# Performance work log

Hardware: AMD Instinct MI355X
Metric: run time of the kernel (lower is better)

## Reference

```python
"""Hybrid streaming-encoder block (DEPTH layers, chunk-causal with CHUNK = 64).

Each layer has two sandwich-normalised sub-layers on one shared residual stream:
  1. Parallel head-group mixer (Hymba style). One combined input projection of
     RMSNorm(x) is split column-wise into
       group A (16 heads x 128): q | k | v | SiLU gate  -> chunked attention over
         the own chunk + 8 previous chunks (gathered 9-chunk key band), with a
         learned per-head bias indexed by clipped relative distance;
       group B (4 channel groups x 512): pool input | SiLU gate -> multi-scale
         causal trailing mean pooling (windows 2/4/8/16, cumulative-sum form)
         minus the token, per-group linear map, learned per-channel scale.
     Gated group outputs are concatenated into one output projection, then
     post-RMSNorm, then added to the residual.
  2. Cross-attention (4 heads) from RMSNorm(x) into RMSNorm(mem), post-RMSNorm,
     residual add.
Inputs: x (BATCH, SEQ, D_MODEL), mem (BATCH, 256, D_MODEL), per-layer weights
stacked on a leading DEPTH axis. Output: (BATCH, SEQ, D_MODEL).
"""
import jax, jax.numpy as jnp
from jax import lax

D_MODEL = 4096
BATCH = 4
SEQ = 2048
DEPTH = 1

CHUNK = 64
N_LEFT_CHUNKS = 8
BAND = N_LEFT_CHUNKS + 1
A_WIDTH = D_MODEL // 2
A_HEAD_DIM = 128
A_HEADS = A_WIDTH // A_HEAD_DIM
REL_MAX = 128
REL_SIZE = REL_MAX + CHUNK
B_WIDTH = D_MODEL - A_WIDTH
POOL_WINDOWS = (2, 4, 8, 16)
B_GROUPS = len(POOL_WINDOWS)
B_GROUP_DIM = B_WIDTH // B_GROUPS
MIX_WIDTH = A_WIDTH + B_WIDTH
IN_COLS = 4 * A_WIDTH + 2 * B_WIDTH
XA_HEADS = 4
XA_HEAD_DIM = D_MODEL // 16
XA_WIDTH = XA_HEADS * XA_HEAD_DIM
N_MEM = 256
EPS = 1e-6
NEG_INF = -1e30


def rmsnorm(x, g):
    xf = x.astype(jnp.float32)
    y = xf * lax.rsqrt(jnp.mean(xf * xf, axis=-1, keepdims=True) + EPS)
    return (y * g.astype(jnp.float32)).astype(x.dtype)


def chunked_rel_attention(q, k, v, rel_bias):
    b, s, h, dh = q.shape
    nc = s // CHUNK
    qc = (q * (dh ** -0.5)).reshape(b, nc, CHUNK, h, dh)
    pad = ((0, 0), (N_LEFT_CHUNKS * CHUNK, 0), (0, 0), (0, 0))
    kp = jnp.pad(k, pad).reshape(b, nc + N_LEFT_CHUNKS, CHUNK, h, dh)
    vp = jnp.pad(v, pad).reshape(b, nc + N_LEFT_CHUNKS, CHUNK, h, dh)
    band_idx = jnp.arange(nc)[:, None] + jnp.arange(BAND)[None, :]
    kb = kp[:, band_idx].reshape(b, nc, BAND * CHUNK, h, dh)
    vb = vp[:, band_idx].reshape(b, nc, BAND * CHUNK, h, dh)
    scores = jnp.einsum('bcqhd,bckhd->bchqk', qc, kb).astype(jnp.float32)
    qi = jnp.arange(CHUNK)[:, None]
    kj = jnp.arange(BAND * CHUNK)[None, :]
    dist = qi + N_LEFT_CHUNKS * CHUNK - kj
    rel_idx = jnp.clip(dist, -(CHUNK - 1), REL_MAX) + (CHUNK - 1)
    bias = rel_bias[:, rel_idx].astype(jnp.float32)
    key_chunk = jnp.arange(nc)[:, None] + jnp.repeat(jnp.arange(BAND), CHUNK)[None, :] - N_LEFT_CHUNKS
    valid = (key_chunk >= 0)[None, :, None, None, :]
    scores = jnp.where(valid, scores + bias[None, None], NEG_INF)
    probs = jax.nn.softmax(scores, axis=-1).astype(v.dtype)
    out = jnp.einsum('bchqk,bckhd->bcqhd', probs, vb)
    return out.reshape(b, s, h * dh)


def multiscale_pool(u, w_pool, pool_scale):
    b, s, c = u.shape
    uf = u.astype(jnp.float32)
    cs = jnp.pad(jnp.cumsum(uf, axis=1), ((0, 0), (1, 0), (0, 0)))
    t = jnp.arange(s)
    groups = []
    for gi, w in enumerate(POOL_WINDOWS):
        lo, hi = gi * B_GROUP_DIM, (gi + 1) * B_GROUP_DIM
        start = jnp.maximum(t + 1 - w, 0)
        count = (t + 1 - start).astype(jnp.float32)
        mean = (cs[:, 1:, lo:hi] - cs[:, start, lo:hi]) / count[None, :, None]
        groups.append(mean - uf[:, :, lo:hi])
    d = jnp.stack(groups, axis=2).astype(u.dtype)
    y = jnp.einsum('bsgi,gio->bsgo', d, w_pool).reshape(b, s, c)
    return y * pool_scale


def mixer_sublayer(x, g_pre, w_in, rel_bias, w_pool, pool_scale, w_out, g_post):
    b, s, _ = x.shape
    h = rmsnorm(x, g_pre)
    proj = h @ w_in
    q, k, v, gate_a, u_b, gate_b = jnp.split(
        proj, [A_WIDTH, 2 * A_WIDTH, 3 * A_WIDTH, 4 * A_WIDTH, 4 * A_WIDTH + B_WIDTH], axis=-1)
    shp = (b, s, A_HEADS, A_HEAD_DIM)
    att = chunked_rel_attention(q.reshape(shp), k.reshape(shp), v.reshape(shp), rel_bias)
    y_a = att * jax.nn.silu(gate_a)
    y_b = multiscale_pool(u_b, w_pool, pool_scale) * jax.nn.silu(gate_b)
    y = jnp.concatenate([y_a, y_b], axis=-1) @ w_out
    return x + rmsnorm(y, g_post)


def memory_xattn_sublayer(x, m, g_pre, w_xq, w_xk, w_xv, w_xo, g_post):
    b, s, _ = x.shape
    h = rmsnorm(x, g_pre)
    q = (h @ w_xq).reshape(b, s, XA_HEADS, XA_HEAD_DIM) * (XA_HEAD_DIM ** -0.5)
    k = (m @ w_xk).reshape(b, m.shape[1], XA_HEADS, XA_HEAD_DIM)
    v = (m @ w_xv).reshape(b, m.shape[1], XA_HEADS, XA_HEAD_DIM)
    scores = jnp.einsum('bshd,bmhd->bhsm', q, k).astype(jnp.float32)
    probs = jax.nn.softmax(scores, axis=-1).astype(v.dtype)
    out = jnp.einsum('bhsm,bmhd->bshd', probs, v).reshape(b, s, XA_WIDTH)
    return x + rmsnorm(out @ w_xo, g_post)


def setup_inputs(seed: int = 0) -> dict:
    key = jax.random.key(seed)
    ks = jax.random.split(key, 18)
    f32 = jnp.float32

    def nrm(k, shape, scale):
        return jax.random.normal(k, shape, f32) * scale

    def gain(k, shape):
        return 1.0 + 0.05 * jax.random.normal(k, shape, f32)

    return {
        "x": nrm(ks[0], (BATCH, SEQ, D_MODEL), 1.0),
        "mem": nrm(ks[1], (BATCH, N_MEM, D_MODEL), 1.0),
        "g_mix_pre": gain(ks[2], (DEPTH, D_MODEL)),
        "w_in": nrm(ks[3], (DEPTH, D_MODEL, IN_COLS), D_MODEL ** -0.5),
        "rel_bias": nrm(ks[4], (DEPTH, A_HEADS, REL_SIZE), 0.5),
        "w_pool": nrm(ks[5], (DEPTH, B_GROUPS, B_GROUP_DIM, B_GROUP_DIM), B_GROUP_DIM ** -0.5),
        "pool_scale": gain(ks[6], (DEPTH, B_WIDTH)),
        "w_out": nrm(ks[7], (DEPTH, MIX_WIDTH, D_MODEL), MIX_WIDTH ** -0.5),
        "g_mix_post": gain(ks[8], (DEPTH, D_MODEL)),
        "g_xa_pre": gain(ks[9], (DEPTH, D_MODEL)),
        "g_mem": gain(ks[10], (DEPTH, D_MODEL)),
        "w_xq": nrm(ks[11], (DEPTH, D_MODEL, XA_WIDTH), D_MODEL ** -0.5),
        "w_xk": nrm(ks[12], (DEPTH, D_MODEL, XA_WIDTH), D_MODEL ** -0.5),
        "w_xv": nrm(ks[13], (DEPTH, D_MODEL, XA_WIDTH), D_MODEL ** -0.5),
        "w_xo": nrm(ks[14], (DEPTH, XA_WIDTH, D_MODEL), XA_WIDTH ** -0.5),
        "g_xa_post": gain(ks[15], (DEPTH, D_MODEL)),
    }


def reference(x, mem, g_mix_pre, w_in, rel_bias, w_pool, pool_scale, w_out, g_mix_post,
              g_xa_pre, g_mem, w_xq, w_xk, w_xv, w_xo, g_xa_post):
    for layer in range(DEPTH):
        x = mixer_sublayer(x, g_mix_pre[layer], w_in[layer], rel_bias[layer], w_pool[layer],
                           pool_scale[layer], w_out[layer], g_mix_post[layer])
        m = rmsnorm(mem, g_mem[layer])
        x = memory_xattn_sublayer(x, m, g_xa_pre[layer], w_xq[layer], w_xk[layer], w_xv[layer],
                                  w_xo[layer], g_xa_post[layer])
    return x
```

## Files before the change

kernel.hip:

```cpp
#include <hip/hip_runtime.h>
#include <cstdio>
#include <cstdint>
#define LAS __attribute__((address_space(3)))
typedef unsigned short bf16_t;
typedef short bf16x8 __attribute__((ext_vector_type(8)));
typedef float f32x4 __attribute__((ext_vector_type(4)));
typedef unsigned u32x4 __attribute__((ext_vector_type(4)));
typedef float f32x16 __attribute__((ext_vector_type(16)));
namespace pg8 {
constexpr int BM = 256, BK = 64, HALF = 128, HTB = HALF * BK * 2  , STAGE_BYTES = 8 * HTB;

__host__ __device__ __forceinline__ int lds_byte(int r, int c) { const int st = (r >> 4) * 2 + (c >> 5), rr = r & 15, cc = c & 31, ob = rr * 64 + cc * 2; return st * 1024 + (ob ^ (((ob >> 9) & 1) << 5)); }
__host__ __device__ __forceinline__ void stage_rc(int b, int& R, int& C) { const int st = b / 1024, sb = b % 1024, swz = sb ^ (((sb >> 9) & 1) << 5); R = (st >> 1) * 16 + swz / 64; C = (st & 1) * 32 + (swz % 64) / 2; }
__host__ __device__ __forceinline__ int perm_slot(int perm, int rho) {
    const int n = rho >> 4, i = rho & 15;
    if (perm == 1) return 8 * (i >> 2) + 4 * n + (i & 3);
    if (perm == 2) return 16 * (i >> 3) + 8 * n + 4 * ((i >> 2) & 1) + (i & 3);
    return rho;
}
struct Unit { const char* A; const char* B; int pm, pn, kind, perm; };
struct Geom { int K, lda, ldb; };

__device__ __forceinline__ unsigned cvt_pk_bf16(float lo, float hi) { unsigned r; asm volatile("v_cvt_pk_bf16_f32 %0, %1, %2" : "=v"(r) : "v"(lo), "v"(hi)); return r; }

template <class Epi, class Sched>
__device__ __forceinline__ void gemm_phase(LAS unsigned char* lds, const Geom g, const Sched& S, const Epi& E) {
    int tid_ = threadIdx.x; asm volatile("" : "+v"(tid_));
    const int tid = tid_, wid = __builtin_amdgcn_readfirstlane(tid >> 6), lane = tid & 63, wr = wid >> 2, wc = wid & 3, fr = lane & 15, fq = lane >> 4;
    const int K = g.K, nt = K / BK;
    int sR[2], sC[2];
#pragma unroll
    for (int i = 0; i < 2; ++i) stage_rc(tid * 16 + i * 8192, sR[i], sC[i]);
    unsigned voffA[2];
#pragma unroll
    for (int i = 0; i < 2; ++i) voffA[i] = (unsigned)(sR[i] * g.lda + sC[i]) * 2u;
#define PG8_SET_VOFFB(dst, prm) do { _Pragma("unroll") for (int _i = 0; _i < 2; ++_i) { const int _R = sR[_i]; const int _Rb = (_R & ~31) + perm_slot((prm), _R & 31); (dst)[_i] = (unsigned)(_Rb * g.ldb + sC[_i]) * 2u; } } while (0)
    const size_t kstep = (size_t)(BK * 2);
    const size_t hstepA = (size_t)HALF * g.lda * 2, hstepB = (size_t)HALF * g.ldb * 2;
    const unsigned ldsw = (unsigned)wid * 1024u;
    const int aoff = lds_byte(wr * 64 + fr, fq * 8), boff = lds_byte(wc * 32 + fr, fq * 8);
#define PG8_SA(b, h) (((b) * 2 + (h)) * HTB)
#define PG8_SB(b, h) ((4 + (b) * 2 + (h)) * HTB)
#define PG8_STAGE(bufoff, gbase, voff) do { _Pragma("unroll") for (int _i = 0; _i < 2; ++_i) \
        __builtin_amdgcn_global_load_lds((const unsigned*)((const char*)(gbase) + (voff)[_i]), (LAS unsigned*)(lds + (bufoff) + ldsw + _i * 8192), 16, 0, 0); } while (0)
#define PG8_LDA(dst, b, h) do { _Pragma("unroll") for (int m = 0; m < 4; ++m) _Pragma("unroll") for (int k = 0; k < 2; ++k) dst[m][k] = *(const LAS bf16x8*)(lds + PG8_SA(b, h) + aoff + m * 2048 + k * 1024); } while (0)
#define PG8_LDB(dst, b, h) do { _Pragma("unroll") for (int n = 0; n < 2; ++n) _Pragma("unroll") for (int k = 0; k < 2; ++k) dst[n][k] = *(const LAS bf16x8*)(lds + PG8_SB(b, h) + boff + n * 2048 + k * 1024); } while (0)
#define PG8_MMA(ai, bj, At, Bt) do { __builtin_amdgcn_s_setprio(1); _Pragma("unroll") for (int m = 0; m < 4; ++m) _Pragma("unroll") for (int n = 0; n < 2; ++n) _Pragma("unroll") for (int k = 0; k < 2; ++k) \
        acc[ai][bj][m][n] = __builtin_amdgcn_mfma_f32_16x16x32_bf16(Bt[n][k], At[m][k], acc[ai][bj][m][n], 0, 0, 0); __builtin_amdgcn_s_setprio(0); } while (0)
#define PG8_WAIT_V(n) asm volatile("s_waitcnt vmcnt(" #n ")" ::: "memory")
#define PG8_WAIT_L(n) asm volatile("s_waitcnt lgkmcnt(" #n ")" ::: "memory")
#define PG8_BAR __builtin_amdgcn_s_barrier()
#define PG8_SCHED __builtin_amdgcn_sched_barrier(0)
    Unit cur, nxt; int ui = 0;
    if (!S.next(0, cur)) return;
    f32x4 acc[2][2][4][2];
#pragma unroll
    for (int a = 0; a < 2; ++a)
#pragma unroll
        for (int b = 0; b < 2; ++b)
#pragma unroll
            for (int m = 0; m < 4; ++m)
#pragma unroll
                for (int n = 0; n < 2; ++n) acc[a][b][m][n] = (f32x4){0.f, 0.f, 0.f, 0.f};
    bf16x8 At[4][2], B0[2][2], B1[2][2];
    unsigned vBc[2], vBn[2];
    PG8_SET_VOFFB(vBc, cur.perm);
    const char* cA = cur.A; const char* cB = cur.B;
    PG8_STAGE(PG8_SB(0, 0), cB, vBc); PG8_STAGE(PG8_SB(0, 1), cB + hstepB, vBc); PG8_STAGE(PG8_SA(0, 0), cA, voffA); PG8_STAGE(PG8_SA(0, 1), cA + hstepA, voffA);
    if (wr == 1) PG8_BAR;
    PG8_WAIT_V(2); PG8_BAR;
    PG8_STAGE(PG8_SB(1, 0), cB + kstep, vBc); PG8_STAGE(PG8_SA(1, 0), cA + kstep, voffA); PG8_STAGE(PG8_SB(1, 1), cB + hstepB + kstep, vBc);
    PG8_WAIT_V(6); PG8_BAR;
    for (;;) {
        const bool has_next = S.next(ui + 1, nxt);
        const char* nA = has_next ? nxt.A : cA; const char* nB = has_next ? nxt.B : cB;
        if (has_next) { PG8_SET_VOFFB(vBn, nxt.perm); } else { vBn[0] = vBc[0]; vBn[1] = vBc[1]; }
        for (int t = 0; t < nt; t += 2) {
            const bool last = (t == nt - 2);
            const char* a1 = cA + (size_t)(t + 1) * kstep;
            const char* a2 = last ? nA : cA + (size_t)(t + 2) * kstep; const char* b2 = last ? nB : cB + (size_t)(t + 2) * kstep;
            const char* a3 = a2 + kstep; const char* b3 = b2 + kstep;
            unsigned vB2[2]; vB2[0] = last ? vBn[0] : vBc[0]; vB2[1] = last ? vBn[1] : vBc[1];
            PG8_LDB(B0, 0, 0); PG8_LDB(B1, 0, 1); PG8_SCHED; PG8_LDA(At, 0, 0); PG8_STAGE(PG8_SA(1, 1), a1 + hstepA, voffA);
            PG8_WAIT_V(8); PG8_WAIT_L(0); PG8_BAR; PG8_MMA(0, 0, At, B0); PG8_MMA(0, 1, At, B1); PG8_BAR; PG8_SCHED;
            PG8_LDA(At, 0, 1); PG8_STAGE(PG8_SB(0, 0), b2, vB2); PG8_STAGE(PG8_SB(0, 1), b2 + hstepB, vB2); PG8_STAGE(PG8_SA(0, 0), a2, voffA);
            PG8_WAIT_V(8); PG8_WAIT_L(0); PG8_BAR; PG8_MMA(1, 0, At, B0); PG8_MMA(1, 1, At, B1); PG8_BAR; PG8_SCHED;
            PG8_LDB(B0, 1, 0); PG8_LDB(B1, 1, 1); PG8_SCHED; PG8_LDA(At, 1, 0); PG8_STAGE(PG8_SA(0, 1), a2 + hstepA, voffA);
            PG8_WAIT_V(8); PG8_WAIT_L(0); PG8_BAR; PG8_MMA(0, 0, At, B0); PG8_MMA(0, 1, At, B1); PG8_BAR; PG8_SCHED;
            PG8_LDA(At, 1, 1); PG8_STAGE(PG8_SB(1, 0), b3, vB2); PG8_STAGE(PG8_SB(1, 1), b3 + hstepB, vB2); PG8_STAGE(PG8_SA(1, 0), a3, voffA);
            PG8_WAIT_V(8); PG8_WAIT_L(0); PG8_BAR; PG8_MMA(1, 0, At, B0); PG8_MMA(1, 1, At, B1); PG8_BAR; PG8_SCHED;
        }
        if (wr == 0) PG8_BAR;
        E(acc, cur, wr, wc, fr, fq);
        if (!has_next) break;
#pragma unroll
        for (int a = 0; a < 2; ++a)
#pragma unroll
            for (int b = 0; b < 2; ++b)
#pragma unroll
                for (int m = 0; m < 4; ++m)
#pragma unroll
                    for (int n = 0; n < 2; ++n) acc[a][b][m][n] = (f32x4){0.f, 0.f, 0.f, 0.f};
        cur = nxt; cA = nA; cB = nB; vBc[0] = vBn[0]; vBc[1] = vBn[1]; ++ui;
        if (wr == 1) PG8_BAR;
    }
    PG8_WAIT_V(0);
    PG8_BAR;
#undef PG8_SET_VOFFB
#undef PG8_SA
#undef PG8_SB
#undef PG8_STAGE
#undef PG8_LDA
#undef PG8_LDB
#undef PG8_MMA
#undef PG8_WAIT_V
#undef PG8_WAIT_L
#undef PG8_BAR
#undef PG8_SCHED
}
}

constexpr int D_MODEL = 4096, BATCH = 4, SEQ = 2048, NTOK = BATCH * SEQ;
constexpr int CHUNK = 64, NCHUNK = SEQ / CHUNK, A_WIDTH = 2048, A_HD = 128, A_HEADS = 16, REL_SIZE = 192;
constexpr int B_WIDTH = 2048, B_GROUPS = 4, B_GD = 512, IN_COLS = 12288;
constexpr int XA_HEADS = 4, XA_HD = 256, XA_WIDTH = 1024, N_MEM = 256, NMTOK = BATCH * N_MEM;
constexpr float EPS = 1e-6f;
constexpr int COL_Q = 0, COL_K = 2048, COL_V = 4096, COL_GA = 6144, COL_U = 8192, COL_GB = 10240;
constexpr int NWAVES = 8;
#ifndef PROBE_MASK
#define PROBE_MASK 0
#endif

constexpr size_t MiB = 1u << 20;
constexpr size_t WS_CTL = 0, CTL_ZERO_BYTES = 192 * 1024;
constexpr size_t WS_WINT = 2 * MiB, WS_WOUTT = 98 * MiB, WS_WXQT = 130 * MiB, WS_WXKT = 138 * MiB, WS_WXVT = 146 * MiB, WS_WXOT = 154 * MiB, WS_WPT = 162 * MiB;
constexpr size_t WS_H = 164 * MiB, WS_MN = 228 * MiB, WS_QS = 236 * MiB, WS_KF = 268 * MiB, WS_VF = 300 * MiB, WS_GA = 332 * MiB, WS_U = 364 * MiB, WS_GB = 396 * MiB, WS_YCAT = 428 * MiB, WS_Y = 492 * MiB, WS_X1 = 620 * MiB, WS_END = 748 * MiB;
constexpr size_t WS_DSCR = WS_Y;
constexpr size_t WS_QP = 300 * MiB, WS_KXF = 364 * MiB, WS_VXF = 366 * MiB, WS_O = 368 * MiB, WS_XS = WS_H;
constexpr int CW_BAR = 4096;
constexpr int CW_RSS1 = 8192, CW_RSS2 = 16384, CW_RSS3 = 24576;
constexpr int CW_CNT1 = 32768, CW_CNT3 = 36864;
constexpr int CW_FD = 45312;
constexpr int CW_F3 = 43520, CW_FKV = 44544;
constexpr int CW_F5 = 40960, CW_F6 = 43008;

constexpr int RING_OFF = 0, RING_BYTES = 131072;
constexpr int LDSCTL_OFF = RING_BYTES, MISC_OFF = LDSCTL_OFF + 320, BIAS_OFF = RING_BYTES + 2048, XCH_OFF = RING_BYTES + 8192;
constexpr int LDS_BYTES = 163840;

__device__ __forceinline__ float bflo(unsigned w) { return __uint_as_float(w << 16); }
__device__ __forceinline__ float bfhi(unsigned w) { return __uint_as_float(w & 0xffff0000u); }
__device__ __forceinline__ unsigned pk2(float lo, float hi) { unsigned r; asm volatile("v_cvt_pk_bf16_f32 %0, %1, %2" : "=v"(r) : "v"(lo), "v"(hi)); return r; }
__device__ __forceinline__ float wave_sum_f(float v) {
#pragma unroll
    for (int o = 32; o > 0; o >>= 1) v += __shfl_xor(v, o);
    return v;
}
#define LDS_WAIT() asm volatile("s_waitcnt lgkmcnt(0)" ::: "memory")
__device__ __forceinline__ void store16_wt(void* p, u32x4 v) { asm volatile("global_store_dwordx4 %0, %1, off sc1\n\ts_nop 1" :: "v"(p), "v"(v) : "memory"); }
__device__ __forceinline__ void store8_wt(void* p, unsigned long long v) { asm volatile("global_store_dwordx2 %0, %1, off sc1\n\ts_nop 1" :: "v"(p), "v"(v) : "memory"); }
__device__ __forceinline__ int launder_i(int v) { asm volatile("" : "+v"(v)); return v; }

#define XB_TMO      128
#define XB_XCNT(j)  (256  + 64 * (j))
#define XB_XSUB(j)  (1280 + 64 * (j))
#define XB_XGEN(j)  (2304 + 64 * (j))
#define XB_TOP      3328
#define XB_TOPGEN   3392
#define XCD_BAR_WORDS 3456
#define XB_SPIN_CAP (1u << 18)
__device__ __forceinline__ unsigned xb_ld(unsigned* p)              { return __hip_atomic_load(p, __ATOMIC_RELAXED, __HIP_MEMORY_SCOPE_AGENT); }
__device__ __forceinline__ unsigned xb_add(unsigned* p, unsigned v) { return __hip_atomic_fetch_add(p, v, __ATOMIC_RELAXED, __HIP_MEMORY_SCOPE_AGENT); }
__device__ __forceinline__ unsigned xb_xcc_id() { return (unsigned)__builtin_amdgcn_s_getreg((3 << 11) | 20) & 0xFu; }
#define XB_SPIN(cond, bar) do { unsigned _sp = 0; while (cond) { __builtin_amdgcn_s_sleep(1); \
    if ((++_sp & 255u) == 0u) { if (xb_ld(&(bar)[XB_TMO])) break; if (_sp > XB_SPIN_CAP) { atomicAdd(&(bar)[XB_TMO], 1u); break; } } } } while (0)
struct XcdBarrier { unsigned* bar; unsigned x; volatile LAS unsigned* st; };
__device__ __forceinline__ XcdBarrier xcd_barrier_post(unsigned* bar, volatile LAS unsigned* st) {
    XcdBarrier b; b.bar = bar; b.x = xb_xcc_id(); b.st = st;
    if (threadIdx.x == 0) (void)xb_add(&bar[XB_XCNT(b.x)], 1u);
    return b;
}
__device__ __forceinline__ void xcd_barrier_complete(unsigned* bar, unsigned x, unsigned& nloc, unsigned& nx) {
    const unsigned G = gridDim.x * gridDim.y * gridDim.z;
    unsigned sum, cnt, mine, sp = 0u;
    for (;;) {
        sum = 0u; cnt = 0u; mine = 0u;
#pragma unroll
        for (unsigned j = 0; j < 16; ++j) { const unsigned c = xb_ld(&bar[XB_XCNT(j)]); sum += c; cnt += (c > 0u) ? 1u : 0u; mine = (j == x) ? c : mine; }
        if (sum == G) break;
        __builtin_amdgcn_s_sleep(1);
        if ((++sp & 255u) == 0u) { if (xb_ld(&bar[XB_TMO])) break; if (sp > XB_SPIN_CAP) { atomicAdd(&bar[XB_TMO], 1u); break; } }
    }
    nloc = mine > 0u ? mine : 1u; nx = cnt > 0u ? cnt : 1u;
}
__device__ __forceinline__ void xcd_barrier(const XcdBarrier& b) {
    asm volatile("s_waitcnt vmcnt(0)" ::: "memory");
    __syncthreads();
    if (threadIdx.x == 0) {
        unsigned* bar = b.bar;
        __builtin_amdgcn_s_waitcnt(0);
        unsigned nloc = b.st[0], nx = b.st[1];
        if (nloc == 0u) { xcd_barrier_complete(bar, b.x, nloc, nx); b.st[0] = nloc; b.st[1] = nx; }
        const unsigned old = xb_add(&bar[XB_XSUB(b.x)], 1u);
        const unsigned gen = old / nloc;
        if (old + 1u == (gen + 1u) * nloc) {
            __builtin_amdgcn_fence(__ATOMIC_RELEASE, "agent");
            asm volatile("s_waitcnt vmcnt(0)" ::: "memory");
            const unsigned og = xb_add(&bar[XB_TOP], 1u);
            const unsigned tg = og / nx;
            if (og + 1u == (tg + 1u) * nx) xb_add(&bar[XB_TOPGEN], 1u);
            else XB_SPIN(xb_ld(&bar[XB_TOPGEN]) == tg, bar);
            __builtin_amdgcn_fence(__ATOMIC_ACQUIRE, "agent");
            xb_add(&bar[XB_XGEN(b.x)], 1u);
            asm volatile("s_waitcnt vmcnt(0)" ::: "memory");
        } else {
            XB_SPIN(xb_ld(&bar[XB_XGEN(b.x)]) == gen, bar);
            __builtin_amdgcn_fence(__ATOMIC_ACQUIRE, "agent");
            asm volatile("s_waitcnt vmcnt(0)" ::: "memory");
        }
    }
    __syncthreads();
}

__device__ __forceinline__ void handoff_signal(unsigned* f) {
    asm volatile("s_waitcnt vmcnt(0)" ::: "memory");
    __syncthreads();
    if (threadIdx.x == 0) (void)xb_add(f, 1u);
}
__device__ __forceinline__ void handoff_wait(unsigned* f, unsigned target, unsigned* bar) {
    if (threadIdx.x == 0) { XB_SPIN(xb_ld(f) < target, bar); __builtin_amdgcn_fence(__ATOMIC_ACQUIRE, "agent"); asm volatile("s_waitcnt vmcnt(0)" ::: "memory"); }
    __syncthreads();
}

struct Order2 { int pm, pn; };
struct StaticOrder {
    int nM, nN, nwg, G, c;
    __device__ void init(int M, int N, int G_, int c_) { nM = M / 256; nN = N / 256; nwg = nM * nN; G = G_; c = c_; }
    __device__ bool next(int i, Order2& u) const {
        const long L = (long)i * G + c; if (L >= nwg) return false;
        int wgid = (int)L; { const int q = nwg / 8, r = nwg % 8, xcd = wgid % 8, off = wgid / 8; wgid = (xcd < r ? xcd * (q + 1) : r * (q + 1) + (xcd - r) * q) + off; }
        const int nig = 8 * nN, gid = wgid / nig, fm = gid * 8, gsz = (nM - fm) < 8 ? (nM - fm) : 8;
        u.pm = fm + ((wgid % nig) % gsz); u.pn = (wgid % nig) / gsz; return true;
    }
};
struct PanelSched {
    const char* A; const char* B; size_t a_tile, b_tile; int G, c, perm;
    __device__ __forceinline__ bool next(int i, pg8::Unit& u) const {
        if (i >= 2 || G != 256) return false;
        const int x = c & 7, j = c >> 3, pm = 16 * i + 4 * (x >> 1) + (j >> 3), pn = 8 * (x & 1) + (j & 7);
        u.A = A + (size_t)pm * a_tile; u.B = B + (size_t)pn * b_tile; u.pm = pm; u.pn = pn; u.kind = 0; u.perm = perm; return true;
    }
};
struct PoolSched {
    const bf16_t* Dscr; const bf16_t* WpT; int G, c;
    __device__ __forceinline__ bool next(int i, pg8::Unit& u) const {
        const int L = i * G + c; if (L >= 256) return false;
        const int g = L >> 6, pn = (L >> 5) & 1, pm = L & 31;
        u.A = (const char*)(Dscr + (size_t)(g * 32 + pm) * 256 * B_GD); u.B = (const char*)(WpT + ((size_t)g * B_GD + pn * 256) * B_GD);
        u.pm = pm; u.pn = pn; u.kind = g; u.perm = 1; return true;
    }
};
struct EpiPool {
    const float* pool_scale; const bf16_t* GB; bf16_t* YCAT;
    __device__ __forceinline__ void operator()(const f32x4 (&acc)[2][2][4][2], const pg8::Unit& u, int wr, int wc, int fr, int fq) const {
        const int row0 = u.pm * 256 + wr * 64 + fr, col0 = u.kind * B_GD + u.pn * 256 + wc * 32 + 8 * fq;
        f32x4 sc[2][2];
#pragma unroll
        for (int bj = 0; bj < 2; ++bj) { sc[bj][0] = *(const f32x4*)(pool_scale + col0 + bj * 128); sc[bj][1] = *(const f32x4*)(pool_scale + col0 + bj * 128 + 4); }
#pragma unroll
        for (int ai = 0; ai < 2; ++ai) {
            u32x4 grs[4][2];
#pragma unroll
            for (int m = 0; m < 4; ++m)
#pragma unroll
                for (int bj = 0; bj < 2; ++bj) grs[m][bj] = *(const u32x4*)(GB + (size_t)(row0 + ai * 128 + m * 16) * B_WIDTH + col0 + bj * 128);
#pragma unroll
            for (int m = 0; m < 4; ++m) { const size_t row = (size_t)(row0 + ai * 128 + m * 16);
#pragma unroll
                for (int bj = 0; bj < 2; ++bj) { const u32x4 gr = grs[m][bj];
                    const f32x4 v0 = acc[ai][bj][m][0] * sc[bj][0], v1 = acc[ai][bj][m][1] * sc[bj][1];
                    u32x4 w; w.x = pg8::cvt_pk_bf16(v0[0] * bflo(gr.x), v0[1] * bfhi(gr.x)); w.y = pg8::cvt_pk_bf16(v0[2] * bflo(gr.y), v0[3] * bfhi(gr.y));
                    w.z = pg8::cvt_pk_bf16(v1[0] * bflo(gr.z), v1[1] * bfhi(gr.z)); w.w = pg8::cvt_pk_bf16(v1[2] * bflo(gr.w), v1[3] * bfhi(gr.w));
                    *(u32x4*)(YCAT + row * D_MODEL + A_WIDTH + col0 + bj * 128) = w; } } }
    }
};
struct XkvSched {
    const bf16_t* Mn; const bf16_t* WxkvT; int G, c;
    __device__ __forceinline__ bool next(int i, pg8::Unit& u) const {
        const int L = i * G + c; if (L >= 256) return false;
        const int ks = L & 7, pn = (L >> 3) & 7, pm = L >> 6;
        const char* mrows = (const char*)(Mn + (size_t)pm * 256 * D_MODEL + ks * 512); const char* wrows = (const char*)(WxkvT + (size_t)pn * 256 * D_MODEL + ks * 512);
        if (pn < 4) { u.A = mrows; u.B = wrows; u.perm = 1; } else { u.A = wrows; u.B = mrows; u.perm = 0; }
        u.pm = pm; u.pn = pn; u.kind = ks; return true;
    }
};
__device__ __forceinline__ size_t kxf_index(int b, int hd, int kb16, int ks) { return ((((size_t)(b * XA_HEADS + hd) * 16 + kb16) * 8 + ks) * 64) * 8; }
__device__ __forceinline__ size_t vxf_index(int b, int hd, int kstep, int db) { return ((((size_t)(b * XA_HEADS + hd) * 8 + kstep) * 16 + db) * 64) * 8; }
constexpr size_t XF_ELEMS = (size_t)BATCH * XA_HEADS * 16 * 8 * 64 * 8;
struct XkvEpi {
    bf16_t* XS;
    __device__ __forceinline__ void operator()(const f32x4 (&acc)[2][2][4][2], const pg8::Unit& u, int wr, int wc, int fr, int fq) const {
        bf16_t* slab = XS + (size_t)u.kind * (2 * XF_ELEMS);
        if (u.pn < 4) {
#pragma unroll
            for (int ai = 0; ai < 2; ++ai)
#pragma unroll
                for (int m = 0; m < 4; ++m) { const int tok = u.pm * 256 + ai * 128 + wr * 64 + m * 16 + fr, b = tok >> 8, key = tok & 255;
#pragma unroll
                    for (int bj = 0; bj < 2; ++bj) { const int dcol = bj * 128 + wc * 32;
                        bf16_t* p = slab + kxf_index(b, u.pn, key >> 4, dcol >> 5) + ((key & 15) + 16 * fq) * 8;
                        const f32x4 v0 = acc[ai][bj][m][0], v1 = acc[ai][bj][m][1];
                        u32x4 w; w.x = pg8::cvt_pk_bf16(v0[0], v0[1]); w.y = pg8::cvt_pk_bf16(v0[2], v0[3]); w.z = pg8::cvt_pk_bf16(v1[0], v1[1]); w.w = pg8::cvt_pk_bf16(v1[2], v1[3]);
                        *(u32x4*)p = w; } }
        } else {
#pragma unroll
            for (int ai = 0; ai < 2; ++ai)
#pragma unroll
                for (int m = 0; m < 4; ++m) { const int d = ai * 128 + wr * 64 + m * 16 + fr;
#pragma unroll
                    for (int bj = 0; bj < 2; ++bj) { const int tok0 = u.pm * 256 + bj * 128 + wc * 32, b = tok0 >> 8, kstep = (tok0 & 255) >> 5;
                        bf16_t* p = slab + XF_ELEMS + vxf_index(b, u.pn - 4, kstep, d >> 4) + ((d & 15) + 16 * fq) * 8;
                        const f32x4 v0 = acc[ai][bj][m][0], v1 = acc[ai][bj][m][1];
                        u32x4 w; w.x = pg8::cvt_pk_bf16(v0[0], v0[1]); w.y = pg8::cvt_pk_bf16(v0[2], v0[3]); w.z = pg8::cvt_pk_bf16(v1[0], v1[1]); w.w = pg8::cvt_pk_bf16(v1[2], v1[3]);
                        *(u32x4*)p = w; } }
        }
    }
};
struct QSplitSched {
    const bf16_t* H2; const bf16_t* WxqT; int G, c;
    __device__ __forceinline__ bool next(int i, pg8::Unit& u) const {
        const int L = i * G + c; if (L >= 256) return false;
        const int x = L & 7, j = L >> 3, pm = 4 * x + (j >> 3), pn = (j >> 1) & 3, ks = j & 1;
        u.A = (const char*)(H2 + (size_t)pm * 256 * D_MODEL + ks * 2048); u.B = (const char*)(WxqT + (size_t)pn * 256 * D_MODEL + ks * 2048);
        u.pm = pm; u.pn = pn; u.kind = ks; u.perm = 1; return true;
    }
};
__device__ __forceinline__ void panel_rowss_exchange(const float (&ps)[2][4], float (&tot)[2][4], float* rss, unsigned* cnt, int pm, int wr, int wc, int fr, int fq, LAS float* xl) {
    LAS float* P = xl; LAS float* T = xl + 1024;
    const int wid = wr * 4 + wc, lane = fq * 16 + fr, tid = wid * 64 + lane, rloc = wr * 64 + fr;
    if (fq == 0) {
#pragma unroll
        for (int ai = 0; ai < 2; ++ai)
#pragma unroll
            for (int m = 0; m < 4; ++m) P[wc * 256 + rloc + ai * 128 + m * 16] = ps[ai][m];
    }
    asm volatile("s_waitcnt lgkmcnt(0)" ::: "memory"); __builtin_amdgcn_s_barrier(); asm volatile("" ::: "memory");
    if (tid < 256) atomicAdd(rss + pm * 256 + tid, (P[tid] + P[256 + tid]) + (P[512 + tid] + P[768 + tid]));
    asm volatile("s_waitcnt vmcnt(0) lgkmcnt(0)" ::: "memory"); __builtin_amdgcn_s_barrier(); asm volatile("" ::: "memory");
    if (wid == 0) {
        unsigned* c = cnt + 64 * pm;
        if (lane == 0) __hip_atomic_fetch_add(c, 1u, __ATOMIC_RELAXED, __HIP_MEMORY_SCOPE_AGENT);
        for (unsigned spin = 0; spin < (1u << 22); ++spin) {
            if ((unsigned)__builtin_amdgcn_readfirstlane(__hip_atomic_load(c, __ATOMIC_RELAXED, __HIP_MEMORY_SCOPE_AGENT)) >= 16u) break;
            __builtin_amdgcn_s_sleep(2);
        }
#pragma unroll
        for (int i = 0; i < 4; ++i) T[lane + 64 * i] = __hip_atomic_load(rss + pm * 256 + lane + 64 * i, __ATOMIC_RELAXED, __HIP_MEMORY_SCOPE_AGENT);
    }
    asm volatile("s_waitcnt vmcnt(0) lgkmcnt(0)" ::: "memory"); __builtin_amdgcn_s_barrier(); asm volatile("" ::: "memory");
#pragma unroll
    for (int ai = 0; ai < 2; ++ai)
#pragma unroll
        for (int m = 0; m < 4; ++m) tot[ai][m] = T[rloc + ai * 128 + m * 16];
}
struct EpiOut {
    float* out; const bf16_t* X1b; const float* g; float* rss; unsigned* cnt; LAS float* xl;
    __device__ __forceinline__ void operator()(const f32x4 (&acc)[2][2][4][2], const pg8::Unit& u, int wr, int wc, int fr, int fq) const {
        float ps[2][4], tot[2][4];
#pragma unroll
        for (int ai = 0; ai < 2; ++ai)
#pragma unroll
            for (int m = 0; m < 4; ++m) { float s = 0.f;
#pragma unroll
                for (int bj = 0; bj < 2; ++bj)
#pragma unroll
                    for (int n = 0; n < 2; ++n) { const f32x4 v = acc[ai][bj][m][n]; s += (v[0] * v[0] + v[1] * v[1]) + (v[2] * v[2] + v[3] * v[3]); }
                s += __shfl_xor(s, 16); s += __shfl_xor(s, 32); ps[ai][m] = s; }
        const int row0 = u.pm * 256 + wr * 64 + fr, col0 = u.pn * 256 + wc * 32 + 4 * fq;
        f32x4 gv[2][2]; unsigned long long xpre[4][2][2];
#pragma unroll
        for (int bj = 0; bj < 2; ++bj)
#pragma unroll
            for (int n = 0; n < 2; ++n) gv[bj][n] = *(const f32x4*)(g + col0 + bj * 128 + n * 16);
#pragma unroll
        for (int m = 0; m < 4; ++m)
#pragma unroll
            for (int bj = 0; bj < 2; ++bj)
#pragma unroll
                for (int n = 0; n < 2; ++n) xpre[m][bj][n] = *(const unsigned long long*)(X1b + (size_t)(row0 + m * 16) * D_MODEL + col0 + bj * 128 + n * 16);
        panel_rowss_exchange(ps, tot, rss, cnt, u.pm, wr, wc, fr, fq, xl);
#pragma unroll
        for (int ai = 0; ai < 2; ++ai) {
            unsigned long long xr[4][2][2];
#pragma unroll
            for (int m = 0; m < 4; ++m)
#pragma unroll
                for (int bj = 0; bj < 2; ++bj)
#pragma unroll
                    for (int n = 0; n < 2; ++n) xr[m][bj][n] = (ai == 0) ? xpre[m][bj][n] : *(const unsigned long long*)(X1b + (size_t)(row0 + ai * 128 + m * 16) * D_MODEL + col0 + bj * 128 + n * 16);
#pragma unroll
            for (int m = 0; m < 4; ++m) { const float rs = rsqrtf(tot[ai][m] * (1.f / D_MODEL) + EPS); float* rowp = out + (size_t)(row0 + ai * 128 + m * 16) * D_MODEL + col0;
#pragma unroll
                for (int bj = 0; bj < 2; ++bj)
#pragma unroll
                    for (int n = 0; n < 2; ++n) { const unsigned lo = (unsigned)xr[m][bj][n], hi = (unsigned)(xr[m][bj][n] >> 32); const f32x4 a = acc[ai][bj][m][n], gg = gv[bj][n];
                        f32x4 o; o[0] = bflo(lo) + a[0] * rs * gg[0]; o[1] = bfhi(lo) + a[1] * rs * gg[1]; o[2] = bflo(hi) + a[2] * rs * gg[2]; o[3] = bfhi(hi) + a[3] * rs * gg[3];
                        *(f32x4*)(rowp + bj * 128 + n * 16) = o; } }
        }
    }
};
struct EpiX1 {
    const float* x; const float* g; bf16_t* X1b; float* rss1; unsigned* cnt1; float* rss2; LAS float* xl; unsigned* f3;
    __device__ __forceinline__ void operator()(const f32x4 (&acc)[2][2][4][2], const pg8::Unit& u, int wr, int wc, int fr, int fq) const {
        float ps[2][4], tot[2][4];
#pragma unroll
        for (int ai = 0; ai < 2; ++ai)
#pragma unroll
            for (int m = 0; m < 4; ++m) { float s = 0.f;
#pragma unroll
                for (int bj = 0; bj < 2; ++bj)
#pragma unroll
                    for (int n = 0; n < 2; ++n) { const f32x4 v = acc[ai][bj][m][n]; s += (v[0] * v[0] + v[1] * v[1]) + (v[2] * v[2] + v[3] * v[3]); }
                s += __shfl_xor(s, 16); s += __shfl_xor(s, 32); ps[ai][m] = s; }
        const int row0 = u.pm * 256 + wr * 64 + fr, col0 = u.pn * 256 + wc * 32 + 8 * fq;
        f32x4 gv[2][2], xpre[4][2];
#pragma unroll
        for (int bj = 0; bj < 2; ++bj) { gv[bj][0] = *(const f32x4*)(g + col0 + bj * 128); gv[bj][1] = *(const f32x4*)(g + col0 + bj * 128 + 4); }
#pragma unroll
        for (int m = 0; m < 4; ++m) { const float* xp = x + (size_t)(row0 + m * 16) * D_MODEL + col0; xpre[m][0] = *(const f32x4*)xp; xpre[m][1] = *(const f32x4*)(xp + 4); }
        panel_rowss_exchange(ps, tot, rss1, cnt1, u.pm, wr, wc, fr, fq, xl);
        float s2[2][4];
#pragma unroll
        for (int ai = 0; ai < 2; ++ai)
#pragma unroll
            for (int m = 0; m < 4; ++m) s2[ai][m] = 0.f;
#pragma unroll
        for (int ai = 0; ai < 2; ++ai)
#pragma unroll
            for (int bj = 0; bj < 2; ++bj) {
                f32x4 xa[4][2];
#pragma unroll
                for (int m = 0; m < 4; ++m) { if (ai == 0 && bj == 0) { xa[m][0] = xpre[m][0]; xa[m][1] = xpre[m][1]; }
                    else { const float* xp = x + (size_t)(row0 + ai * 128 + m * 16) * D_MODEL + col0 + bj * 128; xa[m][0] = *(const f32x4*)xp; xa[m][1] = *(const f32x4*)(xp + 4); } }
#pragma unroll
                for (int m = 0; m < 4; ++m) { const float rs = rsqrtf(tot[ai][m] * (1.f / D_MODEL) + EPS);
                    const f32x4 v0 = xa[m][0] + acc[ai][bj][m][0] * rs * gv[bj][0], v1 = xa[m][1] + acc[ai][bj][m][1] * rs * gv[bj][1];
                    s2[ai][m] += ((v0[0] * v0[0] + v0[1] * v0[1]) + (v0[2] * v0[2] + v0[3] * v0[3])) + ((v1[0] * v1[0] + v1[1] * v1[1]) + (v1[2] * v1[2] + v1[3] * v1[3]));
                    u32x4 w; w.x = pg8::cvt_pk_bf16(v0[0], v0[1]); w.y = pg8::cvt_pk_bf16(v0[2], v0[3]); w.z = pg8::cvt_pk_bf16(v1[0], v1[1]); w.w = pg8::cvt_pk_bf16(v1[2], v1[3]);
                    store16_wt(X1b + (size_t)(row0 + ai * 128 + m * 16) * D_MODEL + col0 + bj * 128, w); }
            }
#pragma unroll
        for (int ai = 0; ai < 2; ++ai)
#pragma unroll
            for (int m = 0; m < 4; ++m) { float s = s2[ai][m]; s += __shfl_xor(s, 16); s += __shfl_xor(s, 32); if (fq == 0) atomicAdd(rss2 + row0 + ai * 128 + m * 16, s); }
        handoff_signal(f3 + (u.pm * 2 + (u.pn >> 3)) * 16);
    }
};
struct EpiBf16 {
    bf16_t* O; size_t kstride; int ldc;
    __device__ __forceinline__ void operator()(const f32x4 (&acc)[2][2][4][2], const pg8::Unit& u, int wr, int wc, int fr, int fq) const {
        const int row0 = u.pm * 256 + wr * 64 + fr, col0 = u.pn * 256 + wc * 32 + 8 * fq;
        bf16_t* Ob = O + (size_t)u.kind * kstride;
#pragma unroll
        for (int ai = 0; ai < 2; ++ai)
#pragma unroll
            for (int m = 0; m < 4; ++m) { bf16_t* rowp = Ob + (size_t)(row0 + ai * 128 + m * 16) * ldc + col0;
#pragma unroll
                for (int bj = 0; bj < 2; ++bj) { const f32x4 v0 = acc[ai][bj][m][0], v1 = acc[ai][bj][m][1];
                    u32x4 w; w.x = pg8::cvt_pk_bf16(v0[0], v0[1]); w.y = pg8::cvt_pk_bf16(v0[2], v0[3]); w.z = pg8::cvt_pk_bf16(v1[0], v1[1]); w.w = pg8::cvt_pk_bf16(v1[2], v1[3]);
                    *(u32x4*)(rowp + bj * 128) = w; } }
    }
};

struct EpiBf16WT {
    bf16_t* O; size_t kstride; int ldc;
    __device__ __forceinline__ void operator()(const f32x4 (&acc)[2][2][4][2], const pg8::Unit& u, int wr, int wc, int fr, int fq) const {
        const int row0 = u.pm * 256 + wr * 64 + fr, col0 = u.pn * 256 + wc * 32 + 8 * fq;
        bf16_t* Ob = O + (size_t)u.kind * kstride;
#pragma unroll
        for (int ai = 0; ai < 2; ++ai)
#pragma unroll
            for (int m = 0; m < 4; ++m) { bf16_t* rowp = Ob + (size_t)(row0 + ai * 128 + m * 16) * ldc + col0;
#pragma unroll
                for (int bj = 0; bj < 2; ++bj) { const f32x4 v0 = acc[ai][bj][m][0], v1 = acc[ai][bj][m][1];
                    u32x4 w; w.x = pg8::cvt_pk_bf16(v0[0], v0[1]); w.y = pg8::cvt_pk_bf16(v0[2], v0[3]); w.z = pg8::cvt_pk_bf16(v1[0], v1[1]); w.w = pg8::cvt_pk_bf16(v1[2], v1[3]);
                    store16_wt(rowp + bj * 128, w); } }
    }
};

struct ProjSched {
    const bf16_t* H; const bf16_t* WinT; StaticOrder so;
    __device__ __forceinline__ bool next(int i, pg8::Unit& u) const {
        Order2 o; if (!so.next(i, o)) return false;
        const int sg_ = o.pn >> 3, seg = (sg_ == 0) ? 4 : (sg_ == 1) ? 0 : (sg_ == 2) ? 1 : (sg_ == 3) ? 5 : (sg_ == 4) ? 3 : 2, cp = o.pn & 7; o.pn = seg * 8 + cp;
        if (seg == 2) { u.A = (const char*)(WinT + (size_t)(COL_V + cp * 256) * D_MODEL); u.B = (const char*)(H + (size_t)o.pm * 256 * D_MODEL); u.pm = cp; u.pn = o.pm; u.kind = 2; u.perm = 2; }
        else { u.A = (const char*)(H + (size_t)o.pm * 256 * D_MODEL); u.B = (const char*)(WinT + (size_t)o.pn * 256 * D_MODEL); u.pm = o.pm; u.pn = cp; u.kind = seg; u.perm = 1; }
        return true;
    }
};
constexpr float QSCALE = 0.08838834764831845f * 1.4426950408889634f;
__device__ __forceinline__ float silu_fast(float x) { return x * __builtin_amdgcn_rcpf(1.f + __builtin_amdgcn_exp2f(-1.4426950408889634f * x)); }
__device__ __forceinline__ size_t kf_index(int b, int h, int kb, int st, int hh, int r) { return ((((size_t)(b * A_HEADS + h) * 64 + kb) * 8 + st) * 64 + hh * 32 + r) * 8; }
__device__ __forceinline__ size_t vf_index(int b, int h, int kb, int s, int db, int hh, int dl) { return (((((size_t)(b * A_HEADS + h) * 64 + kb) * 2 + s) * 4 + db) * 64 + hh * 32 + dl) * 8; }
struct EpiProj {
    bf16_t *Qs, *Kf, *Vf, *GA, *U, *GB;
    __device__ __forceinline__ void operator()(const f32x4 (&acc)[2][2][4][2], const pg8::Unit& u, int wr, int wc, int fr, int fq) const {
        bf16_t* base; int roff[2][4], coff[2];
        if (u.kind == 1) {
            base = Kf;
#pragma unroll
            for (int ai = 0; ai < 2; ++ai)
#pragma unroll
                for (int m = 0; m < 4; ++m) { const int tok = u.pm * 256 + ai * 128 + wr * 64 + m * 16 + fr; roff[ai][m] = ((tok >> 11) * A_HEADS * 64 + ((tok & 2047) >> 5)) * 4096 + (tok & 31) * 8; }
#pragma unroll
            for (int bj = 0; bj < 2; ++bj) coff[bj] = (2 * u.pn + bj) * 64 * 4096 + (2 * wc + (fq >> 1)) * 512 + (fq & 1) * 256;
        } else if (u.kind == 2) {
            base = Vf;
#pragma unroll
            for (int ai = 0; ai < 2; ++ai)
#pragma unroll
                for (int m = 0; m < 4; ++m) { const int vcol = u.pm * 256 + ai * 128 + wr * 64 + m * 16 + fr, d = vcol & 127; roff[ai][m] = (vcol >> 7) * 64 * 4096 + (d >> 5) * 512 + (d & 31) * 8; }
#pragma unroll
            for (int bj = 0; bj < 2; ++bj) { const int tok0 = u.pn * 256 + bj * 128 + wc * 32; coff[bj] = ((tok0 >> 11) * A_HEADS * 64 + ((tok0 & 2047) >> 5)) * 4096 + (fq >> 1) * 2048 + (fq & 1) * 256; }
        } else {
            base = u.kind == 0 ? Qs : (u.kind == 3 ? GA : (u.kind == 4 ? U : GB));
#pragma unroll
            for (int ai = 0; ai < 2; ++ai)
#pragma unroll
                for (int m = 0; m < 4; ++m) roff[ai][m] = (u.pm * 256 + ai * 128 + wr * 64 + m * 16 + fr) * A_WIDTH;
#pragma unroll
            for (int bj = 0; bj < 2; ++bj) coff[bj] = u.pn * 256 + wc * 32 + 8 * fq + bj * 128;
        }
        const bool act = (u.kind == 3) || (u.kind == 5); const float sc = (u.kind == 0) ? QSCALE : 1.f;
#pragma unroll
        for (int ai = 0; ai < 2; ++ai)
#pragma unroll
            for (int m = 0; m < 4; ++m)
#pragma unroll
                for (int bj = 0; bj < 2; ++bj) { f32x4 v0 = acc[ai][bj][m][0], v1 = acc[ai][bj][m][1];
                    if (act) {
#pragma unroll
                        for (int e = 0; e < 4; ++e) { v0[e] = silu_fast(v0[e]); v1[e] = silu_fast(v1[e]); } }
                    v0 = v0 * sc; v1 = v1 * sc;
                    u32x4 w; w.x = pg8::cvt_pk_bf16(v0[0], v0[1]); w.y = pg8::cvt_pk_bf16(v0[2], v0[3]); w.z = pg8::cvt_pk_bf16(v1[0], v1[1]); w.w = pg8::cvt_pk_bf16(v1[2], v1[3]);
                    *(u32x4*)(base + (size_t)(unsigned)(roff[ai][m] + coff[bj])) = w; }
    }
};

template <int W> __device__ __forceinline__ void pool_dtile_w(const bf16_t* up, bf16_t* dp, int tp0, int nchunk) {
    constexpr int NR = W - 1 + 8;
    const float iw = 1.f / (float)W;
#pragma unroll 1
    for (int c = 0; c < nchunk; ++c) {
        u32x4 r[NR];
        const int tpc = tp0 + 8 * c;
#pragma unroll
        for (int i = 0; i < NR; ++i) { int rel = 8 * c + i - (W - 1); rel = rel < -tp0 ? -tp0 : rel; r[i] = *(const u32x4*)(up + (ptrdiff_t)rel * B_WIDTH); }
#pragma unroll
        for (int i = 0; i < W - 1; ++i) { const bool ok = (tpc + i - (W - 1)) >= 0; r[i].x = ok ? r[i].x : 0u; r[i].y = ok ? r[i].y : 0u; r[i].z = ok ? r[i].z : 0u; r[i].w = ok ? r[i].w : 0u; }
        float sm[8];
#pragma unroll
        for (int e = 0; e < 8; ++e) sm[e] = 0.f;
#define POOL_ACC(raw_, sgn_) do { sm[0] += sgn_ bflo(raw_.x); sm[1] += sgn_ bfhi(raw_.x); sm[2] += sgn_ bflo(raw_.y); sm[3] += sgn_ bfhi(raw_.y); sm[4] += sgn_ bflo(raw_.z); sm[5] += sgn_ bfhi(raw_.z); sm[6] += sgn_ bflo(raw_.w); sm[7] += sgn_ bfhi(raw_.w); } while (0)
#pragma unroll
        for (int i = 0; i < W - 1; ++i) POOL_ACC(r[i], +);
#pragma unroll
        for (int k = 0; k < 8; ++k) {
            const u32x4 cur = r[W - 1 + k]; POOL_ACC(cur, +);
            if (k > 0) POOL_ACC(r[k - 1], -);
            const int tp = tpc + k; const float ic = (tp + 1 >= W) ? iw : 1.f / (float)(tp + 1);
            u32x4 o; o.x = pk2(sm[0] * ic - bflo(cur.x), sm[1] * ic - bfhi(cur.x)); o.y = pk2(sm[2] * ic - bflo(cur.y), sm[3] * ic - bfhi(cur.y));
            o.z = pk2(sm[4] * ic - bflo(cur.z), sm[5] * ic - bfhi(cur.z)); o.w = pk2(sm[6] * ic - bflo(cur.w), sm[7] * ic - bfhi(cur.w));
            store16_wt(dp + (size_t)(8 * c + k) * B_GD, o);
        }
#undef POOL_ACC
    }
}

struct Frame {
    LAS unsigned char* lds;
    int tid, lane, wave, G, gw, NGW;
};

__device__ __forceinline__ void p0_transpose_item(const float* W, int K, int N, bf16_t* WT, LAS float* scr, int item, int lane, const float* kscale = nullptr) {
    const int nblk = N / 32, kb = item / nblk, nb = item % nblk, k0 = 64 * kb, n0 = 32 * nb;
    f32x4 ld[8];
#pragma unroll
    for (int i = 0; i < 8; ++i) ld[i] = __builtin_nontemporal_load((const f32x4*)(W + (size_t)(k0 + 8 * i + (lane >> 3)) * N + n0 + 4 * (lane & 7)));
#pragma unroll
    for (int i = 0; i < 8; ++i) { LAS float* d = scr + (8 * i + (lane >> 3)) * 33 + 4 * (lane & 7); d[0] = ld[i][0]; d[1] = ld[i][1]; d[2] = ld[i][2]; d[3] = ld[i][3]; }
    LDS_WAIT(); asm volatile("" ::: "memory");
    const int c = lane & 7;
    f32x4 k0s = {1.f, 1.f, 1.f, 1.f}, k1s = {1.f, 1.f, 1.f, 1.f};
    if (kscale) { k0s = *(const f32x4*)(kscale + k0 + 8 * c); k1s = *(const f32x4*)(kscale + k0 + 8 * c + 4); }
#pragma unroll
    for (int j = 0; j < 4; ++j) { const int n = (lane >> 3) + 8 * j; const LAS float* s = scr + (8 * c) * 33 + n;
        u32x4 o; o.x = pk2(s[0 * 33] * k0s[0], s[1 * 33] * k0s[1]); o.y = pk2(s[2 * 33] * k0s[2], s[3 * 33] * k0s[3]); o.z = pk2(s[4 * 33] * k1s[0], s[5 * 33] * k1s[1]); o.w = pk2(s[6 * 33] * k1s[2], s[7 * 33] * k1s[3]);
        *(u32x4*)(WT + (size_t)(n0 + n) * K + k0 + 8 * c) = o; }
    LDS_WAIT(); asm volatile("" ::: "memory");
}
template <int NR> __device__ __forceinline__ void rms_rows_to_bf16(const float* const (&xrow)[NR], const LAS f32x4* g, bf16_t* const (&orow)[NR], int lane) {
    f32x4 v[NR][16];
#pragma unroll
    for (int r = 0; r < NR; ++r)
#pragma unroll
        for (int j = 0; j < 16; ++j) v[r][j] = __builtin_nontemporal_load((const f32x4*)xrow[r] + lane + 64 * j);
#pragma unroll
    for (int r = 0; r < NR; ++r) { float s = 0.f;
#pragma unroll
        for (int j = 0; j < 16; ++j) s += (v[r][j].x * v[r][j].x + v[r][j].y * v[r][j].y) + (v[r][j].z * v[r][j].z + v[r][j].w * v[r][j].w);
        const float rs = rsqrtf(wave_sum_f(s) * (1.f / D_MODEL) + EPS);
        unsigned long long* o8 = (unsigned long long*)orow[r] + lane;
#pragma unroll
        for (int j = 0; j < 16; ++j) { const f32x4 gg = g[lane + 64 * j];
            o8[64 * j] = (unsigned long long)pk2(v[r][j].x * rs * gg.x, v[r][j].y * rs * gg.y) | ((unsigned long long)pk2(v[r][j].z * rs * gg.z, v[r][j].w * rs * gg.w) << 32); } }
}

struct Args { const float* in[16]; float* out; unsigned char* ws; };

__global__ void __launch_bounds__(NWAVES * 64, 2) mk_fwd(Args args) {
    extern __shared__ __attribute__((aligned(16))) unsigned char lds_raw[];
    Frame F;
    F.lds = (LAS unsigned char*)lds_raw;
    F.tid = threadIdx.x; F.lane = F.tid & 63; F.wave = __builtin_amdgcn_readfirstlane(F.tid >> 6);
    F.G = gridDim.x; F.gw = (int)blockIdx.x * NWAVES + F.wave; F.NGW = F.G * NWAVES;
    volatile LAS unsigned* MISC = (volatile LAS unsigned*)(F.lds + MISC_OFF);
    unsigned char* ws = args.ws;
    for (int u = F.tid; u < (LDS_BYTES - LDSCTL_OFF) / 4; u += NWAVES * 64) ((LAS unsigned*)(F.lds + LDSCTL_OFF))[u] = 0u;
    __syncthreads();
    XcdBarrier bar = xcd_barrier_post((unsigned*)(ws + WS_CTL) + CW_BAR, MISC + 8);
#define GRID_BAR() xcd_barrier(bar)
#define PHASE_BEGIN(k) for (int rep_ = 0; rep_ <= ((PROBE_MASK >> (k)) & 1); ++rep_) {
#define PHASE_END() GRID_BAR(); }
#define PHASE_END_NOBAR() }

    const float* x = args.in[0]; const float* mem = args.in[1]; const float* g_mix_pre = args.in[2]; const float* w_in = args.in[3];
    const float* rel_bias = args.in[4]; const float* w_pool = args.in[5]; const float* pool_scale = args.in[6]; const float* w_out = args.in[7];
    const float* g_mix_post = args.in[8]; const float* g_xa_pre = args.in[9]; const float* g_mem = args.in[10]; const float* w_xq = args.in[11];
    const float* w_xk = args.in[12]; const float* w_xv = args.in[13]; const float* w_xo = args.in[14]; const float* g_xa_post = args.in[15];
    float* out = args.out;
    bf16_t* WinT = (bf16_t*)(ws + WS_WINT); bf16_t* WoutT = (bf16_t*)(ws + WS_WOUTT); bf16_t* WxqT = (bf16_t*)(ws + WS_WXQT); bf16_t* WxkT = (bf16_t*)(ws + WS_WXKT);
    bf16_t* WxvT = (bf16_t*)(ws + WS_WXVT); bf16_t* WxoT = (bf16_t*)(ws + WS_WXOT); bf16_t* WpT = (bf16_t*)(ws + WS_WPT);
    bf16_t* H = (bf16_t*)(ws + WS_H); bf16_t* Mn = (bf16_t*)(ws + WS_MN); bf16_t* YCAT = (bf16_t*)(ws + WS_YCAT);
    bf16_t* Qs = (bf16_t*)(ws + WS_QS); bf16_t* Kf = (bf16_t*)(ws + WS_KF); bf16_t* Vf = (bf16_t*)(ws + WS_VF); bf16_t* GA = (bf16_t*)(ws + WS_GA); bf16_t* U = (bf16_t*)(ws + WS_U); bf16_t* GB = (bf16_t*)(ws + WS_GB);
    bf16_t* X1b = (bf16_t*)(ws + WS_X1); bf16_t* Dscr = (bf16_t*)(ws + WS_DSCR);
    bf16_t* Qp = (bf16_t*)(ws + WS_QP); bf16_t* KXf = (bf16_t*)(ws + WS_KXF); bf16_t* VXf = (bf16_t*)(ws + WS_VXF); bf16_t* O = (bf16_t*)(ws + WS_O); bf16_t* XS = (bf16_t*)(ws + WS_XS);
    LAS float* scr = (LAS float*)(F.lds + RING_OFF + F.wave * 16384);

    PHASE_BEGIN(0)
    {
        const int lane = launder_i(F.lane);
        constexpr int I_IN = (D_MODEL / 64) * (IN_COLS / 32), I_OUT = (D_MODEL / 64) * (D_MODEL / 32), I_XQ = (D_MODEL / 64) * (XA_WIDTH / 32), I_XO = (XA_WIDTH / 64) * (D_MODEL / 32), I_P = (B_GD / 64) * (B_GD / 32);
        constexpr int NITEMS = I_IN + I_OUT + 3 * I_XQ + I_XO + 4 * I_P;
        for (int it = F.gw; it < NITEMS; it += F.NGW) {
            int r = it;
            if (r < I_IN) { p0_transpose_item(w_in, D_MODEL, IN_COLS, WinT, scr, r, lane); continue; } r -= I_IN;
            if (r < I_OUT) { p0_transpose_item(w_out, D_MODEL, D_MODEL, WoutT, scr, r, lane); continue; } r -= I_OUT;
            if (r < I_XQ) { p0_transpose_item(w_xq, D_MODEL, XA_WIDTH, WxqT, scr, r, lane, g_xa_pre); continue; } r -= I_XQ;
            if (r < I_XQ) { p0_transpose_item(w_xk, D_MODEL, XA_WIDTH, WxkT, scr, r, lane); continue; } r -= I_XQ;
            if (r < I_XQ) { p0_transpose_item(w_xv, D_MODEL, XA_WIDTH, WxvT, scr, r, lane); continue; } r -= I_XQ;
            if (r < I_XO) { p0_transpose_item(w_xo, XA_WIDTH, D_MODEL, WxoT, scr, r, lane); continue; } r -= I_XO;
            const int g = r / I_P; p0_transpose_item(w_pool + (size_t)g * B_GD * B_GD, B_GD, B_GD, WpT + (size_t)g * B_GD * B_GD, scr, r % I_P, lane);
        }
        __syncthreads();
        { LAS f32x4* gl = (LAS f32x4*)(F.lds + RING_OFF);
          for (int i = launder_i(F.tid); i < 2048; i += NWAVES * 64) gl[i] = (i < 1024) ? ((const f32x4*)g_mix_pre)[i] : ((const f32x4*)g_mem)[i - 1024]; }
        __syncthreads();
        { const LAS f32x4* gx = (const LAS f32x4*)(F.lds + RING_OFF); const LAS f32x4* gm = gx + 1024;
          for (int m = 2 * F.gw; m < NTOK; m += 2 * F.NGW) {
              const float* const xr[2] = {x + (size_t)m * D_MODEL, x + (size_t)(m + 1) * D_MODEL}; bf16_t* const orow[2] = {H + (size_t)m * D_MODEL, H + (size_t)(m + 1) * D_MODEL};
              rms_rows_to_bf16<2>(xr, gx, orow, lane); }
          for (int m = F.gw; m < NMTOK; m += F.NGW) { const float* const xr[1] = {mem + (size_t)m * D_MODEL}; bf16_t* const orow[1] = {Mn + (size_t)m * D_MODEL}; rms_rows_to_bf16<1>(xr, gm, orow, lane); } }
    }
    PHASE_END()

    PHASE_BEGIN(1)
    {
        ProjSched S; S.H = H; S.WinT = WinT; S.so.init(NTOK, IN_COLS, F.G, (int)blockIdx.x);
        EpiProj E; E.Qs = Qs; E.Kf = Kf; E.Vf = Vf; E.GA = GA; E.U = U; E.GB = GB;
        pg8::Geom g; g.K = D_MODEL; g.lda = D_MODEL; g.ldb = D_MODEL;
        pg8::gemm_phase(F.lds + RING_OFF, g, S, E);
    }
    PHASE_END()

    PHASE_BEGIN(2)
    {
        const int lane = launder_i(F.lane);
        for (int rep2_ = 0; rep2_ <= ((PROBE_MASK >> 11) & 1); ++rep2_)
        {
            const int w = F.wave, hh = w >> 2, ci = (w >> 1) & 1, qh = w & 1, r32 = lane & 31, hi = lane >> 5, kvsel = (w >> 1) & 1;
            LAS unsigned char* ring = F.lds + RING_OFF;
            LAS float* btab = (LAS float*)(F.lds + BIAS_OFF);
#define ATT_WAIT_V(n) asm volatile("s_waitcnt vmcnt(" #n ")" ::: "memory")
#define ATT_BAR() do { asm volatile("s_waitcnt lgkmcnt(0)" ::: "memory"); __builtin_amdgcn_s_barrier(); asm volatile("" ::: "memory"); } while (0)
            for (int ui = (int)blockIdx.x; ui < 512; ui += F.G) {
                const int hp = ui & 7, cp = (ui >> 3) & 15, b = ui >> 7;
                const int c0 = 2 * cp, h0 = 2 * hp, h = h0 + hh, c = c0 + ci;
                const int kc_lo = c0 >= 8 ? c0 - 8 : 0, nst = 2 * (c0 + 2 - kc_lo);
                for (int i = F.tid; i < 1536; i += NWAVES * 64) { const int e = i >= 768 ? 1 : 0, idx = 703 - (i - 768 * e); const float* rb = rel_bias + (h0 + e) * REL_SIZE;
                    btab[i] = (idx < 0 || idx >= 640) ? -3.0e38f : (rb[idx < 191 ? idx : 191] - rb[191]) * 1.4426950408889634f; }
                bf16x8 qf[8];
                { const int lq = launder_i(lane); const bf16_t* qp = Qs + ((size_t)b * SEQ + c * CHUNK + 32 * qh + (lq & 31)) * A_WIDTH + h * A_HD + 8 * (lq >> 5);
#pragma unroll
                  for (int st = 0; st < 8; ++st) qf[st] = *(const bf16x8*)(qp + 16 * st); }
                const bf16_t* src0 = (kvsel ? Vf : Kf) + ((size_t)(b * A_HEADS + h) * 64 + 2 * kc_lo) * 4096 + (4 * qh) * 512 + launder_i(lane) * 8;
                const unsigned dst0 = (unsigned)(hh * 16384 + kvsel * 8192 + (4 * qh) * 1024);
                const int nch = nst >> 1, rot = (c0 >= 8) ? (10 - kc_lo % 10) % 10 : 0;
#define ATT_VB(q_) (2 * ((((q_) >> 1) + rot) >= nch ? ((q_) >> 1) + rot - nch : ((q_) >> 1) + rot) + ((q_) & 1))
#define ATT_STAGE(s_) do { const bf16_t* sp_ = src0 + (size_t)ATT_VB(s_) * 4096; const unsigned d_ = (unsigned)(((s_) & 3) * 32768) + dst0; \
                    _Pragma("unroll") for (int i_ = 0; i_ < 4; ++i_) __builtin_amdgcn_global_load_lds((const unsigned*)(sp_ + i_ * 512), (LAS unsigned*)(ring + d_ + i_ * 1024), 16, 0, 0); } while (0)
                ATT_STAGE(0); ATT_STAGE(1); ATT_STAGE(2);
                const LAS float* bp0 = btab + hh * 768 + 703 - (32 * qh + r32 + 575 - 4 * hi - 64 * (kc_lo - c + 8));
                const int s_lo = (ci == 1 && c0 >= 8) ? 2 : 0, s_hi = (ci == 0) ? nst - 2 : nst;
                const LAS float* bpm = btab + hh * 768;
#define ATT_BP(q_) ((ATT_VB(q_) >= s_lo && ATT_VB(q_) < s_hi) ? bp0 + 32 * ATT_VB(q_) : bpm)
                float m_run = -1e30f, l_run = 0.f;
                f32x16 o[4];
#pragma unroll
                for (int db = 0; db < 4; ++db)
#pragma unroll
                    for (int r = 0; r < 16; ++r) o[db][r] = 0.f;
                f32x16 sA, sB;
#define ATT_MAX3(d_, a_, b_, c_) asm("v_max3_f32 %0, %1, %2, %3" : "=v"(d_) : "v"(a_), "v"(b_), "v"(c_))
#define ATT_CVT(d_, a_, b_) do { typedef __bf16 bf2_ __attribute__((ext_vector_type(2))); typedef float f2_ __attribute__((ext_vector_type(2))); f2_ t_; t_[0] = (a_); t_[1] = (b_); d_ = __builtin_bit_cast(unsigned, __builtin_convertvector(t_, bf2_)); } while (0)
#define ATT_QK_LOADS(q_, S_, BP_) const LAS bf16x8* kp_ = (const LAS bf16x8*)(ring + ((q_) & 3) * 32768 + hh * 16384) + lane; bf16x8 kf_[8]; \
                    _Pragma("unroll") for (int st = 0; st < 8; ++st) kf_[st] = kp_[st * 64]; \
                    { const LAS float* bp_ = (BP_); _Pragma("unroll") for (int r = 0; r < 16; ++r) S_[r] = bp_[(r & 3) + 8 * (r >> 2)]; }
#define ATT_PV_LOADS(p_) const LAS bf16x8* vp_ = (const LAS bf16x8*)(ring + ((p_) & 3) * 32768 + hh * 16384 + 8192) + lane; bf16x8 vf_[8]; \
                    _Pragma("unroll") for (int i = 0; i < 8; ++i) vf_[i] = vp_[i * 64];
#define ATT_QK_MFMA(S_) _Pragma("unroll") for (int st = 0; st < 8; ++st) S_ = __builtin_amdgcn_mfma_f32_32x32x16_bf16(kf_[st], qf[st], S_, 0, 0, 0);
#define ATT_SOFTMAX(S_) float ps0_ = 0.f; \
                    _Pragma("unroll") for (int r = 0; r < 16; ++r) { S_[r] = __builtin_amdgcn_exp2f(S_[r] - m_run); ps0_ += S_[r]; } \
                    bf16x8 pf_[2]; _Pragma("unroll") for (int s2 = 0; s2 < 2; ++s2) { u32x4 pw_; ATT_CVT(pw_.x, S_[8 * s2 + 0], S_[8 * s2 + 1]); ATT_CVT(pw_.y, S_[8 * s2 + 2], S_[8 * s2 + 3]); \
                        ATT_CVT(pw_.z, S_[8 * s2 + 4], S_[8 * s2 + 5]); ATT_CVT(pw_.w, S_[8 * s2 + 6], S_[8 * s2 + 7]); pf_[s2] = __builtin_bit_cast(bf16x8, pw_); }
#define ATT_PV_MFMA() _Pragma("unroll") for (int s2 = 0; s2 < 2; ++s2) _Pragma("unroll") for (int db = 0; db < 4; ++db) o[db] = __builtin_amdgcn_mfma_f32_32x32x16_bf16(vf_[s2 * 4 + db], pf_[s2], o[db], 0, 0, 0);
#define ATT_NEWMAX(S_) { float a_, b_, c_, d_, e_; ATT_MAX3(a_, S_[0], S_[1], S_[2]); ATT_MAX3(b_, S_[3], S_[4], S_[5]); ATT_MAX3(c_, S_[6], S_[7], S_[8]); ATT_MAX3(d_, S_[9], S_[10], S_[11]); \
                    ATT_MAX3(e_, S_[12], S_[13], S_[14]); ATT_MAX3(a_, a_, b_, c_); ATT_MAX3(d_, d_, e_, S_[15]); float mx_; ATT_MAX3(mx_, a_, d_, d_); \
                    { const auto sw_ = __builtin_amdgcn_permlane32_swap(__float_as_uint(mx_), __float_as_uint(mx_), false, false); float x0_ = __uint_as_float(sw_[0]), x1_ = __uint_as_float(sw_[1]); ATT_MAX3(mx_, x0_, x1_, x1_); } \
                    if (!__all(mx_ <= m_run + 8.f)) { const float mn_ = fmaxf(m_run, mx_), alpha_ = __builtin_amdgcn_exp2f(m_run - mn_); \
                        _Pragma("unroll") for (int db = 0; db < 4; ++db) _Pragma("unroll") for (int r = 0; r < 16; ++r) o[db][r] *= alpha_; \
                        l_run *= alpha_; m_run = mn_; } }
#define ATT_SYNC(q_) do { if ((q_) + 1 < nst) ATT_WAIT_V(4); else ATT_WAIT_V(0); ATT_BAR(); if ((q_) + 2 < nst) ATT_STAGE((q_) + 2); } while (0)
#define ATT_BOTH(q_, NXT_, CUR_, BP_) do { ATT_QK_LOADS(q_, NXT_, BP_) __builtin_amdgcn_sched_barrier(0); \
                        ATT_SOFTMAX(CUR_) ATT_QK_MFMA(NXT_) ATT_PV_LOADS((q_) - 1) \
                        __builtin_amdgcn_sched_group_barrier(0x008, 1, 0); __builtin_amdgcn_sched_group_barrier(0x402, 7, 0); \
                        _Pragma("unroll") for (int g_ = 0; g_ < 7; ++g_) { __builtin_amdgcn_sched_group_barrier(0x008, 1, 0); __builtin_amdgcn_sched_group_barrier(0x100, 1, 0); __builtin_amdgcn_sched_group_barrier(0x402, 7, 0); } \
                        __builtin_amdgcn_sched_group_barrier(0x100, 1, 0); \
                        __builtin_amdgcn_sched_barrier(0); ATT_PV_MFMA() l_run += ps0_; ATT_NEWMAX(NXT_) } while (0)
#define ATT_QKONLY(q_, NXT_) do { ATT_QK_LOADS(q_, NXT_, ATT_BP(q_)) __builtin_amdgcn_sched_barrier(0); ATT_QK_MFMA(NXT_) ATT_NEWMAX(NXT_) } while (0)
#define ATT_SMONLY(p_, CUR_) do { ATT_PV_LOADS(p_) __builtin_amdgcn_sched_barrier(0); ATT_SOFTMAX(CUR_) ATT_PV_MFMA() l_run += ps0_; } while (0)
                ATT_WAIT_V(8); ATT_BAR();
                ATT_QKONLY(0, sA);
#pragma unroll 1
                for (int q = 1; q < nst - 3; q += 2) {
                    ATT_SYNC(q); ATT_BOTH(q, sB, sA, ATT_BP(q));
                    ATT_SYNC(q + 1); ATT_BOTH(q + 1, sA, sB, ATT_BP(q + 1));
                }
                ATT_SYNC(nst - 3); ATT_BOTH(nst - 3, sB, sA, ATT_BP(nst - 3));
                ATT_SYNC(nst - 2); ATT_BOTH(nst - 2, sA, sB, ATT_BP(nst - 2));
                ATT_SYNC(nst - 1); ATT_BOTH(nst - 1, sB, sA, ATT_BP(nst - 1));
                ATT_SMONLY(nst - 1, sB);
#undef ATT_SYNC
#undef ATT_BP
#undef ATT_BOTH
#undef ATT_QKONLY
#undef ATT_SMONLY
#undef ATT_NEWMAX
#undef ATT_PV_MFMA
#undef ATT_SOFTMAX
#undef ATT_QK_MFMA
#undef ATT_PV_LOADS
#undef ATT_QK_LOADS
#undef ATT_CVT
#undef ATT_MAX3
                ATT_BAR();
                const float inv = 1.f / (l_run + __shfl_xor(l_run, 32));
                { LAS unsigned char* scw = ring + w * 16384 + r32 * 512;
#pragma unroll
                  for (int db = 0; db < 4; ++db)
#pragma unroll
                      for (int g4 = 0; g4 < 4; ++g4) { f32x4 v_; v_[0] = o[db][4 * g4 + 0] * inv; v_[1] = o[db][4 * g4 + 1] * inv; v_[2] = o[db][4 * g4 + 2] * inv; v_[3] = o[db][4 * g4 + 3] * inv;
                          *(LAS f32x4*)(scw + (((8 * db + 2 * g4 + hi) ^ r32) << 4)) = v_; } }
                { const int le = launder_i(lane), qr = le >> 4, k8 = le & 15;
                  const size_t orow = (size_t)b * SEQ + c * CHUNK + 32 * qh + qr;
                  const bf16_t* gap = GA + orow * A_WIDTH + h * A_HD + 8 * k8;
                  bf16_t* yp = YCAT + orow * D_MODEL + h * A_HD + 8 * k8;
                  u32x4 gr[8];
#pragma unroll
                  for (int i = 0; i < 8; ++i) gr[i] = *(const u32x4*)(gap + (size_t)(4 * i) * A_WIDTH);
                  const LAS unsigned char* scr_ = ring + w * 16384;
#pragma unroll
                  for (int i = 0; i < 8; ++i) { const int q_ = 4 * i + qr; const LAS unsigned char* rp_ = scr_ + q_ * 512 + (((2 * k8) ^ q_) << 4);
                      const f32x4 a0 = *(const LAS f32x4*)rp_, a1 = *(const LAS f32x4*)((const LAS unsigned char*)((unsigned)(size_t)rp_ ^ 16u));
                      u32x4 ov; ov.x = pg8::cvt_pk_bf16(a0[0] * bflo(gr[i].x), a0[1] * bfhi(gr[i].x)); ov.y = pg8::cvt_pk_bf16(a0[2] * bflo(gr[i].y), a0[3] * bfhi(gr[i].y));
                      ov.z = pg8::cvt_pk_bf16(a1[0] * bflo(gr[i].z), a1[1] * bfhi(gr[i].z)); ov.w = pg8::cvt_pk_bf16(a1[2] * bflo(gr[i].w), a1[3] * bfhi(gr[i].w));
                      *(u32x4*)(yp + (size_t)(4 * i) * D_MODEL) = ov; } }
                asm volatile("s_waitcnt vmcnt(0)" ::: "memory");
                ATT_BAR();
            }
#undef ATT_STAGE
#undef ATT_VB
#undef ATT_WAIT_V
#undef ATT_BAR
        }
    }
    for (int rep2_ = 0; rep2_ <= ((PROBE_MASK >> 12) & 1); ++rep2_)
    {
        const int L = (int)blockIdx.x;
        for (int rep3_ = 0; rep3_ <= ((PROBE_MASK >> 14) & 1); ++rep3_)
        if (L < 256) {
            const int tid = launder_i(F.tid), cg = tid & 63, sg = tid >> 6, g = L >> 6, pn = (L >> 5) & 1, pm = L & 31;
            const int row0 = pm * 256 + pn * 128 + sg * 16, tp0 = row0 & (SEQ - 1);
            const bf16_t* up = U + (size_t)row0 * B_WIDTH + g * B_GD + cg * 8;
            bf16_t* dp = Dscr + ((size_t)(g * 32 + pm) * 256 + pn * 128 + sg * 16) * B_GD + cg * 8;
            if (g == 0) pool_dtile_w<2>(up, dp, tp0, 2); else if (g == 1) pool_dtile_w<4>(up, dp, tp0, 2); else if (g == 2) pool_dtile_w<8>(up, dp, tp0, 2); else pool_dtile_w<16>(up, dp, tp0, 2);
        }
        { unsigned* fd = (unsigned*)(ws + WS_CTL) + CW_FD + ((L >> 6) * 32 + (L & 31)) * 16;
          handoff_signal(fd); handoff_wait(fd, 2u, (unsigned*)(ws + WS_CTL) + CW_BAR); }
        PoolSched S; S.Dscr = Dscr; S.WpT = WpT; S.G = F.G; S.c = (int)blockIdx.x;
        EpiPool E; E.pool_scale = pool_scale; E.GB = GB; E.YCAT = YCAT;
        pg8::Geom g; g.K = B_GD; g.lda = B_GD; g.ldb = B_GD;
        for (int rep3_ = 0; rep3_ <= ((PROBE_MASK >> 15) & 1); ++rep3_)
        pg8::gemm_phase(F.lds + RING_OFF, g, S, E);
    }
    for (int rep2_ = 0; rep2_ <= ((PROBE_MASK >> 13) & 1); ++rep2_)
    {
        XkvSched S; S.Mn = Mn; S.WxkvT = WxkT; S.G = F.G; S.c = (int)blockIdx.x;
        XkvEpi E; E.XS = XS;
        pg8::Geom g; g.K = 512; g.lda = D_MODEL; g.ldb = D_MODEL;
        pg8::gemm_phase(F.lds + RING_OFF, g, S, E);
    }
    PHASE_END()

    PHASE_BEGIN(5)
    {
        const int tid = launder_i(F.tid);
        for (size_t i8 = (size_t)blockIdx.x * (NWAVES * 64) + tid; i8 < 2 * XF_ELEMS / 8; i8 += (size_t)F.G * (NWAVES * 64)) {
            const bf16_t* p = XS + i8 * 8;
            u32x4 t[8];
#pragma unroll
            for (int sl = 0; sl < 8; ++sl) t[sl] = *(const u32x4*)(p + (size_t)sl * 2 * XF_ELEMS);
            f32x4 a0 = {0.f, 0.f, 0.f, 0.f}, a1 = {0.f, 0.f, 0.f, 0.f};
#pragma unroll
            for (int sl = 0; sl < 8; ++sl) { a0.x += bflo(t[sl].x); a0.y += bfhi(t[sl].x); a0.z += bflo(t[sl].y); a0.w += bfhi(t[sl].y); a1.x += bflo(t[sl].z); a1.y += bfhi(t[sl].z); a1.z += bflo(t[sl].w); a1.w += bfhi(t[sl].w); }
            u32x4 o; o.x = pk2(a0.x, a0.y); o.y = pk2(a0.z, a0.w); o.z = pk2(a1.x, a1.y); o.w = pk2(a1.z, a1.w);
            store16_wt(KXf + i8 * 8, o);
        }
        handoff_signal((unsigned*)(ws + WS_CTL) + CW_FKV + ((int)blockIdx.x >> 4) * 16);
    }
    {
        PanelSched S; S.A = (const char*)YCAT; S.B = (const char*)WoutT; S.a_tile = (size_t)256 * D_MODEL * 2; S.b_tile = (size_t)256 * D_MODEL * 2; S.G = F.G; S.c = (int)blockIdx.x; S.perm = 1;
        EpiX1 E; E.x = x; E.g = g_mix_post; E.X1b = X1b; E.rss1 = (float*)(ws + WS_CTL) + CW_RSS1; E.cnt1 = (unsigned*)(ws + WS_CTL) + CW_CNT1; E.rss2 = (float*)(ws + WS_CTL) + CW_RSS2; E.xl = (LAS float*)(F.lds + XCH_OFF); E.f3 = (unsigned*)(ws + WS_CTL) + CW_F3;
        pg8::Geom g; g.K = D_MODEL; g.lda = D_MODEL; g.ldb = D_MODEL;
        pg8::gemm_phase(F.lds + RING_OFF, g, S, E);
    }
    PHASE_END_NOBAR()

    PHASE_BEGIN(7)
    {
        { const int L = (int)blockIdx.x, j = L >> 3; handoff_wait((unsigned*)(ws + WS_CTL) + CW_F3 + ((4 * (L & 7) + (j >> 3)) * 2 + (j & 1)) * 16, 8u, (unsigned*)(ws + WS_CTL) + CW_BAR); }
        QSplitSched S; S.H2 = X1b; S.WxqT = WxqT; S.G = F.G; S.c = (int)blockIdx.x;
        EpiBf16WT E; E.O = Qp; E.kstride = (size_t)NTOK * XA_WIDTH; E.ldc = XA_WIDTH;
        pg8::Geom g; g.K = 2048; g.lda = D_MODEL; g.ldb = D_MODEL;
        pg8::gemm_phase(F.lds + RING_OFF, g, S, E);
    }
    PHASE_END_NOBAR()
    {
        const int L = (int)blockIdx.x, x = L & 7, j = L >> 3, pm = 4 * x + (j >> 3), pn = (j >> 1) & 3;
        unsigned* f5 = (unsigned*)(ws + WS_CTL) + CW_F5 + (pm * 4 + pn) * 16;
        handoff_signal(f5);
        handoff_wait(f5, 2u, (unsigned*)(ws + WS_CTL) + CW_BAR);
        handoff_wait((unsigned*)(ws + WS_CTL) + CW_FKV + ((pm >> 3) * 4 + pn) * 16, 16u, (unsigned*)(ws + WS_CTL) + CW_BAR);
    }

    PHASE_BEGIN(8)
    {
        const int lane = launder_i(F.lane);
        const int ql = lane & 15, g = lane >> 4, w = F.wave;
        LAS unsigned char* ring = F.lds + RING_OFF;
#define XA_WAIT_V(n) asm volatile("s_waitcnt vmcnt(" #n ")" ::: "memory")
#define XA_BAR() do { asm volatile("s_waitcnt lgkmcnt(0)" ::: "memory"); __builtin_amdgcn_s_barrier(); asm volatile("" ::: "memory"); } while (0)
#define XA_STAGE(src_, half_) do { _Pragma("unroll") for (int i_ = 0; i_ < 8; ++i_) __builtin_amdgcn_global_load_lds((const unsigned*)((src_) + (size_t)(half_) * 32768 + i_ * 512), \
            (LAS unsigned*)(ring + (half_) * 65536 + w * 8192 + i_ * 1024), 16, 0, 0); } while (0)
        for (int ui = (int)blockIdx.x; ui < 256; ui += F.G) {
            const int pm6 = 4 * (ui & 7) + (ui >> 6), hd = (ui >> 4) & 3, qb = (pm6 & 7) * 2 + ((ui >> 3) & 1), b = pm6 >> 3;
            const size_t row = (size_t)b * SEQ + qb * 128 + w * 16 + ql;
            u32x4 qa[8], qb2[8];
            { const bf16_t* qp = Qp + row * XA_WIDTH + hd * XA_HD + 8 * g;
#pragma unroll
              for (int ks = 0; ks < 8; ++ks) { qa[ks] = *(const u32x4*)(qp + 32 * ks); qb2[ks] = *(const u32x4*)(qp + (size_t)NTOK * XA_WIDTH + 32 * ks); } }
            const bf16_t* ksrc = KXf + kxf_index(b, hd, 0, 0) + (size_t)(8 * w) * 512 + lane * 8;
            const bf16_t* vsrc = VXf + vxf_index(b, hd, 0, 0) + (size_t)(8 * w) * 512 + lane * 8;
            XA_STAGE(ksrc, 0); XA_STAGE(ksrc, 1);
            bf16x8 qf[8];
            { const float QS2 = 0.0625f * 1.4426950408889634f * rsqrtf(__hip_atomic_load((float*)(ws + WS_CTL) + CW_RSS2 + row, __ATOMIC_RELAXED, __HIP_MEMORY_SCOPE_AGENT) * (1.f / D_MODEL) + EPS);
#pragma unroll
              for (int ks = 0; ks < 8; ++ks) { const u32x4 a = qa[ks], c = qb2[ks];
                  u32x4 wq; wq.x = pg8::cvt_pk_bf16((bflo(a.x) + bflo(c.x)) * QS2, (bfhi(a.x) + bfhi(c.x)) * QS2); wq.y = pg8::cvt_pk_bf16((bflo(a.y) + bflo(c.y)) * QS2, (bfhi(a.y) + bfhi(c.y)) * QS2);
                  wq.z = pg8::cvt_pk_bf16((bflo(a.z) + bflo(c.z)) * QS2, (bfhi(a.z) + bfhi(c.z)) * QS2); wq.w = pg8::cvt_pk_bf16((bflo(a.w) + bflo(c.w)) * QS2, (bfhi(a.w) + bfhi(c.w)) * QS2);
                  qf[ks] = __builtin_bit_cast(bf16x8, wq); } }
            f32x4 st[16];
            const LAS bf16x8* lfp = (const LAS bf16x8*)ring + lane;
            XA_WAIT_V(8); XA_BAR();
#pragma unroll
            for (int kb = 0; kb < 8; ++kb) { f32x4 acc = {0.f, 0.f, 0.f, 0.f};
#pragma unroll
                for (int ks = 0; ks < 8; ++ks) acc = __builtin_amdgcn_mfma_f32_16x16x32_bf16(lfp[(kb * 8 + ks) * 64], qf[ks], acc, 0, 0, 0);
                st[kb] = acc; }
            XA_BAR();
            XA_STAGE(vsrc, 0);
            XA_WAIT_V(8); XA_BAR();
#pragma unroll
            for (int kb = 0; kb < 8; ++kb) { f32x4 acc = {0.f, 0.f, 0.f, 0.f};
#pragma unroll
                for (int ks = 0; ks < 8; ++ks) acc = __builtin_amdgcn_mfma_f32_16x16x32_bf16(lfp[4096 + (kb * 8 + ks) * 64], qf[ks], acc, 0, 0, 0);
                st[8 + kb] = acc; }
            XA_BAR();
            XA_STAGE(vsrc, 1);
            float mx = -3.0e38f;
#pragma unroll
            for (int kb = 0; kb < 16; ++kb) mx = fmaxf(fmaxf(mx, fmaxf(st[kb][0], st[kb][1])), fmaxf(st[kb][2], st[kb][3]));
            mx = fmaxf(mx, __shfl_xor(mx, 16)); mx = fmaxf(mx, __shfl_xor(mx, 32));
            float l = 0.f;
#pragma unroll
            for (int kb = 0; kb < 16; ++kb)
#pragma unroll
                for (int e = 0; e < 4; ++e) { st[kb][e] = __builtin_amdgcn_exp2f(st[kb][e] - mx); l += st[kb][e]; }
            l += __shfl_xor(l, 16); l += __shfl_xor(l, 32);
            const float inv = 1.f / l;
            f32x4 o[16];
#pragma unroll
            for (int db = 0; db < 16; ++db) o[db] = (f32x4){0.f, 0.f, 0.f, 0.f};
            XA_WAIT_V(8); XA_BAR();
#pragma unroll
            for (int kstep = 0; kstep < 4; ++kstep) {
                u32x4 pw; pw.x = pg8::cvt_pk_bf16(st[2 * kstep][0], st[2 * kstep][1]); pw.y = pg8::cvt_pk_bf16(st[2 * kstep][2], st[2 * kstep][3]);
                pw.z = pg8::cvt_pk_bf16(st[2 * kstep + 1][0], st[2 * kstep + 1][1]); pw.w = pg8::cvt_pk_bf16(st[2 * kstep + 1][2], st[2 * kstep + 1][3]);
                const bf16x8 pf = __builtin_bit_cast(bf16x8, pw);
#pragma unroll
                for (int db = 0; db < 16; ++db) o[db] = __builtin_amdgcn_mfma_f32_16x16x32_bf16(lfp[(kstep * 16 + db) * 64], pf, o[db], 0, 0, 0);
            }
            XA_WAIT_V(0); XA_BAR();
#pragma unroll
            for (int kstep = 4; kstep < 8; ++kstep) {
                u32x4 pw; pw.x = pg8::cvt_pk_bf16(st[2 * kstep][0], st[2 * kstep][1]); pw.y = pg8::cvt_pk_bf16(st[2 * kstep][2], st[2 * kstep][3]);
                pw.z = pg8::cvt_pk_bf16(st[2 * kstep + 1][0], st[2 * kstep + 1][1]); pw.w = pg8::cvt_pk_bf16(st[2 * kstep + 1][2], st[2 * kstep + 1][3]);
                const bf16x8 pf = __builtin_bit_cast(bf16x8, pw);
#pragma unroll
                for (int db = 0; db < 16; ++db) o[db] = __builtin_amdgcn_mfma_f32_16x16x32_bf16(lfp[4096 + ((kstep - 4) * 16 + db) * 64], pf, o[db], 0, 0, 0);
            }
            XA_BAR();
            { LAS unsigned char* sw_ = ring + w * 8192 + ql * 512 + (g & 1) * 8;
#pragma unroll
              for (int db = 0; db < 16; ++db)
                  *(LAS unsigned long long*)(sw_ + (((2 * db + (g >> 1)) ^ ql) << 4)) = (unsigned long long)pg8::cvt_pk_bf16(o[db][0] * inv, o[db][1] * inv) | ((unsigned long long)pg8::cvt_pk_bf16(o[db][2] * inv, o[db][3] * inv) << 32);
              const int le = launder_i(lane), rr = le >> 5, cc = le & 31;
              bf16_t* op = O + ((size_t)b * SEQ + qb * 128 + w * 16 + rr) * XA_WIDTH + hd * XA_HD + cc * 8;
#pragma unroll
              for (int i = 0; i < 8; ++i) { const int r_ = 2 * i + rr; const u32x4 v_ = *(const LAS u32x4*)(ring + w * 8192 + r_ * 512 + ((cc ^ r_) << 4)); store16_wt(op + (size_t)(2 * i) * XA_WIDTH, v_); } }
            asm volatile("s_waitcnt vmcnt(0)" ::: "memory");
        }
#undef XA_WAIT_V
#undef XA_BAR
#undef XA_STAGE
    }
    PHASE_END_NOBAR()
    {
        const int c = (int)blockIdx.x;
        unsigned* f6 = (unsigned*)(ws + WS_CTL) + CW_F6;
        handoff_signal(f6 + (4 * (c & 7) + (c >> 6)) * 16);
        const int pm0 = 4 * ((c & 7) >> 1) + (c >> 6);
        handoff_wait(f6 + pm0 * 16, 8u, (unsigned*)(ws + WS_CTL) + CW_BAR);
        handoff_wait(f6 + (16 + pm0) * 16, 8u, (unsigned*)(ws + WS_CTL) + CW_BAR);
    }

    PHASE_BEGIN(9)
    {
        PanelSched S; S.A = (const char*)O; S.B = (const char*)WxoT; S.a_tile = (size_t)256 * XA_WIDTH * 2; S.b_tile = (size_t)256 * XA_WIDTH * 2; S.G = F.G; S.c = (int)blockIdx.x; S.perm = 0;
        EpiOut E; E.out = out; E.X1b = X1b; E.g = g_xa_post; E.rss = (float*)(ws + WS_CTL) + CW_RSS3; E.cnt = (unsigned*)(ws + WS_CTL) + CW_CNT3; E.xl = (LAS float*)(F.lds + XCH_OFF);
        pg8::Geom g; g.K = XA_WIDTH; g.lda = XA_WIDTH; g.ldb = XA_WIDTH;
        pg8::gemm_phase(F.lds + RING_OFF, g, S, E);
    }
    PHASE_END_NOBAR()
}

extern "C" void kernel_launch(void* const* d_in, const int* in_sizes, int n_in, void* d_out, int out_size, void* d_ws, size_t ws_size, hipStream_t stream) {
    static int grid = 0;
    if (grid == 0) {
        if (n_in != 16 || in_sizes[0] != NTOK * D_MODEL || out_size != NTOK * D_MODEL || ws_size < WS_END) { fprintf(stderr, "kernel_launch: unexpected shapes (n_in %d, ws %zu)\n", n_in, ws_size); grid = -1; return; }
        int dev = 0, cus = 0, per_cu = 0;
        if (hipGetDevice(&dev) != hipSuccess || hipDeviceGetAttribute(&cus, hipDeviceAttributeMultiprocessorCount, dev) != hipSuccess) { grid = -1; return; }
        if (hipFuncSetAttribute((const void*)mk_fwd, hipFuncAttributeMaxDynamicSharedMemorySize, LDS_BYTES) != hipSuccess) { fprintf(stderr, "kernel_launch: hipFuncSetAttribute failed\n"); grid = -1; return; }
        if (hipOccupancyMaxActiveBlocksPerMultiprocessor(&per_cu, (const void*)mk_fwd, NWAVES * 64, LDS_BYTES) != hipSuccess || per_cu < 1) { fprintf(stderr, "kernel_launch: occupancy query says %d workgroups per CU\n", per_cu); (void)hipGetLastError(); grid = -1; return; }
        if (cus != 256) { fprintf(stderr, "kernel_launch: built for a 256-CU device (got %d CUs)\n", cus); grid = -1; return; }
        grid = cus;
    }
    if (grid < 0) return;
    if (hipMemsetAsync((char*)d_ws + WS_CTL, 0, CTL_ZERO_BYTES, stream) != hipSuccess) return;
    Args a{};
    for (int i = 0; i < 16; ++i) a.in[i] = (const float*)d_in[i];
    a.out = (float*)d_out; a.ws = (unsigned char*)d_ws;
    hipLaunchKernelGGL(mk_fwd, dim3(grid), dim3(NWAVES * 64), LDS_BYTES, stream, a);
}
```

Baseline: 1.193 ms.

## Defer pre-norm scaling into projection epilogue, replace phase barriers with fine handoffs

The pre-mix RMSNorm is split up. Raw x is converted to bf16 with per-row rsqrt saved, and the norm gain is folded into the transposed w_in. Row scales are then applied in the projection epilogue from LDS. The residual epilogue reads the bf16 copy instead of fp32 x, and the workspace buffers are relocated to fit. Several global phase barriers become per-panel flag handoffs (attention-to-output-projection, xkv-to-repack), with combined double waits. The change also prefetches Q for the next attention unit, builds the bias table only once, and uses write-through stores. Reading bf16 x in the residual add loses precision, and the bias table now depends on each block's first unit having the same head pair.

```diff
diff --git a/kernel.hip b/kernel.hip
--- a/kernel.hip
+++ b/kernel.hip
@@ -136,11 +136,13 @@
 constexpr size_t WS_WINT = 2 * MiB, WS_WOUTT = 98 * MiB, WS_WXQT = 130 * MiB, WS_WXKT = 138 * MiB, WS_WXVT = 146 * MiB, WS_WXOT = 154 * MiB, WS_WPT = 162 * MiB;
 constexpr size_t WS_H = 164 * MiB, WS_MN = 228 * MiB, WS_QS = 236 * MiB, WS_KF = 268 * MiB, WS_VF = 300 * MiB, WS_GA = 332 * MiB, WS_U = 364 * MiB, WS_GB = 396 * MiB, WS_YCAT = 428 * MiB, WS_Y = 492 * MiB, WS_X1 = 620 * MiB, WS_END = 748 * MiB;
 constexpr size_t WS_DSCR = WS_Y;
-constexpr size_t WS_QP = 300 * MiB, WS_KXF = 364 * MiB, WS_VXF = 366 * MiB, WS_O = 368 * MiB, WS_XS = WS_H;
+constexpr size_t WS_QP = 528 * MiB, WS_KXF = 524 * MiB, WS_VXF = 526 * MiB, WS_O = 560 * MiB, WS_XS = WS_WINT;
 constexpr int CW_BAR = 4096;
 constexpr int CW_RSS1 = 8192, CW_RSS2 = 16384, CW_RSS3 = 24576;
 constexpr int CW_CNT1 = 32768, CW_CNT3 = 36864;
+constexpr size_t WS_RS0 = 256 * 1024;
 constexpr int CW_FD = 45312;
+constexpr int CW_FY = 44800, CW_FX = 47360;
 constexpr int CW_F3 = 43520, CW_FKV = 44544;
 constexpr int CW_F5 = 40960, CW_F6 = 43008;
 
@@ -232,6 +234,11 @@
     __syncthreads();
 }
 
+__device__ __forceinline__ void handoff_wait2(unsigned* fa, unsigned ta, unsigned* fb, unsigned tb, unsigned* bar) {
+    if (threadIdx.x == 0) { XB_SPIN(xb_ld(fa) < ta, bar); XB_SPIN(xb_ld(fb) < tb, bar); __builtin_amdgcn_fence(__ATOMIC_ACQUIRE, "agent"); asm volatile("s_waitcnt vmcnt(0)" ::: "memory"); }
+    __syncthreads();
+}
+
 struct Order2 { int pm, pn; };
 struct StaticOrder {
     int nM, nN, nwg, G, c;
@@ -281,7 +288,7 @@
                     const f32x4 v0 = acc[ai][bj][m][0] * sc[bj][0], v1 = acc[ai][bj][m][1] * sc[bj][1];
                     u32x4 w; w.x = pg8::cvt_pk_bf16(v0[0] * bflo(gr.x), v0[1] * bfhi(gr.x)); w.y = pg8::cvt_pk_bf16(v0[2] * bflo(gr.y), v0[3] * bfhi(gr.y));
                     w.z = pg8::cvt_pk_bf16(v1[0] * bflo(gr.z), v1[1] * bfhi(gr.z)); w.w = pg8::cvt_pk_bf16(v1[2] * bflo(gr.w), v1[3] * bfhi(gr.w));
-                    *(u32x4*)(YCAT + row * D_MODEL + A_WIDTH + col0 + bj * 128) = w; } } }
+                    store16_wt(YCAT + row * D_MODEL + A_WIDTH + col0 + bj * 128, w); } } }
     }
 };
 struct XkvSched {
@@ -311,7 +318,7 @@
                         bf16_t* p = slab + kxf_index(b, u.pn, key >> 4, dcol >> 5) + ((key & 15) + 16 * fq) * 8;
                         const f32x4 v0 = acc[ai][bj][m][0], v1 = acc[ai][bj][m][1];
                         u32x4 w; w.x = pg8::cvt_pk_bf16(v0[0], v0[1]); w.y = pg8::cvt_pk_bf16(v0[2], v0[3]); w.z = pg8::cvt_pk_bf16(v1[0], v1[1]); w.w = pg8::cvt_pk_bf16(v1[2], v1[3]);
-                        *(u32x4*)p = w; } }
+                        store16_wt(p, w); } }
         } else {
 #pragma unroll
             for (int ai = 0; ai < 2; ++ai)
@@ -322,7 +329,7 @@
                         bf16_t* p = slab + XF_ELEMS + vxf_index(b, u.pn - 4, kstep, d >> 4) + ((d & 15) + 16 * fq) * 8;
                         const f32x4 v0 = acc[ai][bj][m][0], v1 = acc[ai][bj][m][1];
                         u32x4 w; w.x = pg8::cvt_pk_bf16(v0[0], v0[1]); w.y = pg8::cvt_pk_bf16(v0[2], v0[3]); w.z = pg8::cvt_pk_bf16(v1[0], v1[1]); w.w = pg8::cvt_pk_bf16(v1[2], v1[3]);
-                        *(u32x4*)p = w; } }
+                        store16_wt(p, w); } }
         }
     }
 };
@@ -410,7 +417,7 @@
     }
 };
 struct EpiX1 {
-    const float* x; const float* g; bf16_t* X1b; float* rss1; unsigned* cnt1; float* rss2; LAS float* xl; unsigned* f3;
+    const bf16_t* xb; const float* g; bf16_t* X1b; float* rss1; unsigned* cnt1; float* rss2; LAS float* xl; unsigned* f3;
     __device__ __forceinline__ void operator()(const f32x4 (&acc)[2][2][4][2], const pg8::Unit& u, int wr, int wc, int fr, int fq) const {
         float ps[2][4], tot[2][4];
 #pragma unroll
@@ -423,37 +430,42 @@
                     for (int n = 0; n < 2; ++n) { const f32x4 v = acc[ai][bj][m][n]; s += (v[0] * v[0] + v[1] * v[1]) + (v[2] * v[2] + v[3] * v[3]); }
                 s += __shfl_xor(s, 16); s += __shfl_xor(s, 32); ps[ai][m] = s; }
         const int row0 = u.pm * 256 + wr * 64 + fr, col0 = u.pn * 256 + wc * 32 + 8 * fq;
-        f32x4 gv[2][2], xpre[4][2];
+        f32x4 gv[2][2]; u32x4 xpre[2][4];
 #pragma unroll
         for (int bj = 0; bj < 2; ++bj) { gv[bj][0] = *(const f32x4*)(g + col0 + bj * 128); gv[bj][1] = *(const f32x4*)(g + col0 + bj * 128 + 4); }
 #pragma unroll
-        for (int m = 0; m < 4; ++m) { const float* xp = x + (size_t)(row0 + m * 16) * D_MODEL + col0; xpre[m][0] = *(const f32x4*)xp; xpre[m][1] = *(const f32x4*)(xp + 4); }
+        for (int bj = 0; bj < 2; ++bj)
+#pragma unroll
+            for (int m = 0; m < 4; ++m) xpre[bj][m] = *(const u32x4*)(xb + (size_t)(row0 + m * 16) * D_MODEL + col0 + bj * 128);
         panel_rowss_exchange(ps, tot, rss1, cnt1, u.pm, wr, wc, fr, fq, xl);
+        if (u.pm >= 16 && threadIdx.x == 0) (void)xb_add(f3 + ((u.pm - 16) * 2 + (u.pn >> 3)) * 16, 1u);
         float s2[2][4];
 #pragma unroll
         for (int ai = 0; ai < 2; ++ai)
 #pragma unroll
             for (int m = 0; m < 4; ++m) s2[ai][m] = 0.f;
 #pragma unroll
-        for (int ai = 0; ai < 2; ++ai)
-#pragma unroll
-            for (int bj = 0; bj < 2; ++bj) {
-                f32x4 xa[4][2];
-#pragma unroll
-                for (int m = 0; m < 4; ++m) { if (ai == 0 && bj == 0) { xa[m][0] = xpre[m][0]; xa[m][1] = xpre[m][1]; }
-                    else { const float* xp = x + (size_t)(row0 + ai * 128 + m * 16) * D_MODEL + col0 + bj * 128; xa[m][0] = *(const f32x4*)xp; xa[m][1] = *(const f32x4*)(xp + 4); } }
-#pragma unroll
-                for (int m = 0; m < 4; ++m) { const float rs = rsqrtf(tot[ai][m] * (1.f / D_MODEL) + EPS);
-                    const f32x4 v0 = xa[m][0] + acc[ai][bj][m][0] * rs * gv[bj][0], v1 = xa[m][1] + acc[ai][bj][m][1] * rs * gv[bj][1];
+        for (int ai = 0; ai < 2; ++ai) {
+            u32x4 xh[2][4];
+#pragma unroll
+            for (int bj = 0; bj < 2; ++bj)
+#pragma unroll
+                for (int m = 0; m < 4; ++m) xh[bj][m] = (ai == 0) ? xpre[bj][m] : *(const u32x4*)(xb + (size_t)(row0 + 128 + m * 16) * D_MODEL + col0 + bj * 128);
+#pragma unroll
+            for (int bj = 0; bj < 2; ++bj)
+#pragma unroll
+                for (int m = 0; m < 4; ++m) { const float rs = rsqrtf(tot[ai][m] * (1.f / D_MODEL) + EPS); const u32x4 xr = xh[bj][m];
+                    const f32x4 xa0 = {bflo(xr.x), bfhi(xr.x), bflo(xr.y), bfhi(xr.y)}, xa1 = {bflo(xr.z), bfhi(xr.z), bflo(xr.w), bfhi(xr.w)};
+                    const f32x4 v0 = xa0 + acc[ai][bj][m][0] * rs * gv[bj][0], v1 = xa1 + acc[ai][bj][m][1] * rs * gv[bj][1];
                     s2[ai][m] += ((v0[0] * v0[0] + v0[1] * v0[1]) + (v0[2] * v0[2] + v0[3] * v0[3])) + ((v1[0] * v1[0] + v1[1] * v1[1]) + (v1[2] * v1[2] + v1[3] * v1[3]));
                     u32x4 w; w.x = pg8::cvt_pk_bf16(v0[0], v0[1]); w.y = pg8::cvt_pk_bf16(v0[2], v0[3]); w.z = pg8::cvt_pk_bf16(v1[0], v1[1]); w.w = pg8::cvt_pk_bf16(v1[2], v1[3]);
                     store16_wt(X1b + (size_t)(row0 + ai * 128 + m * 16) * D_MODEL + col0 + bj * 128, w); }
-            }
+        }
 #pragma unroll
         for (int ai = 0; ai < 2; ++ai)
 #pragma unroll
             for (int m = 0; m < 4; ++m) { float s = s2[ai][m]; s += __shfl_xor(s, 16); s += __shfl_xor(s, 32); if (fq == 0) atomicAdd(rss2 + row0 + ai * 128 + m * 16, s); }
-        handoff_signal(f3 + (u.pm * 2 + (u.pn >> 3)) * 16);
+        if (u.pm >= 16) handoff_signal(f3 + (u.pm * 2 + (u.pn >> 3)) * 16);
     }
 };
 struct EpiBf16 {
@@ -503,7 +515,7 @@
 __device__ __forceinline__ size_t kf_index(int b, int h, int kb, int st, int hh, int r) { return ((((size_t)(b * A_HEADS + h) * 64 + kb) * 8 + st) * 64 + hh * 32 + r) * 8; }
 __device__ __forceinline__ size_t vf_index(int b, int h, int kb, int s, int db, int hh, int dl) { return (((((size_t)(b * A_HEADS + h) * 64 + kb) * 2 + s) * 4 + db) * 64 + hh * 32 + dl) * 8; }
 struct EpiProj {
-    bf16_t *Qs, *Kf, *Vf, *GA, *U, *GB;
+    bf16_t *Qs, *Kf, *Vf, *GA, *U, *GB; const LAS float* rsl;
     __device__ __forceinline__ void operator()(const f32x4 (&acc)[2][2][4][2], const pg8::Unit& u, int wr, int wc, int fr, int fq) const {
         bf16_t* base; int roff[2][4], coff[2];
         if (u.kind == 1) {
@@ -532,49 +544,61 @@
             for (int bj = 0; bj < 2; ++bj) coff[bj] = u.pn * 256 + wc * 32 + 8 * fq + bj * 128;
         }
         const bool act = (u.kind == 3) || (u.kind == 5); const float sc = (u.kind == 0) ? QSCALE : 1.f;
+        float rrow[2][4]; f32x4 rc0[2], rc1[2];
+        if (u.kind == 2) {
+#pragma unroll
+            for (int bj = 0; bj < 2; ++bj) { const LAS float* rp = rsl + bj * 128 + wc * 32 + 16 * (fq >> 1) + 4 * (fq & 1); rc0[bj] = *(const LAS f32x4*)rp; rc1[bj] = *(const LAS f32x4*)(rp + 8); }
+#pragma unroll
+            for (int ai = 0; ai < 2; ++ai)
+#pragma unroll
+                for (int m = 0; m < 4; ++m) rrow[ai][m] = 1.f;
+        } else {
+#pragma unroll
+            for (int ai = 0; ai < 2; ++ai)
+#pragma unroll
+                for (int m = 0; m < 4; ++m) rrow[ai][m] = rsl[ai * 128 + wr * 64 + m * 16 + fr] * sc;
+#pragma unroll
+            for (int bj = 0; bj < 2; ++bj) { rc0[bj] = (f32x4){1.f, 1.f, 1.f, 1.f}; rc1[bj] = rc0[bj]; }
+        }
 #pragma unroll
         for (int ai = 0; ai < 2; ++ai)
 #pragma unroll
             for (int m = 0; m < 4; ++m)
 #pragma unroll
-                for (int bj = 0; bj < 2; ++bj) { f32x4 v0 = acc[ai][bj][m][0], v1 = acc[ai][bj][m][1];
+                for (int bj = 0; bj < 2; ++bj) { f32x4 v0 = acc[ai][bj][m][0] * rrow[ai][m] * rc0[bj], v1 = acc[ai][bj][m][1] * rrow[ai][m] * rc1[bj];
                     if (act) {
 #pragma unroll
                         for (int e = 0; e < 4; ++e) { v0[e] = silu_fast(v0[e]); v1[e] = silu_fast(v1[e]); } }
-                    v0 = v0 * sc; v1 = v1 * sc;
                     u32x4 w; w.x = pg8::cvt_pk_bf16(v0[0], v0[1]); w.y = pg8::cvt_pk_bf16(v0[2], v0[3]); w.z = pg8::cvt_pk_bf16(v1[0], v1[1]); w.w = pg8::cvt_pk_bf16(v1[2], v1[3]);
                     *(u32x4*)(base + (size_t)(unsigned)(roff[ai][m] + coff[bj])) = w; }
     }
 };
 
-template <int W> __device__ __forceinline__ void pool_dtile_w(const bf16_t* up, bf16_t* dp, int tp0, int nchunk) {
-    constexpr int NR = W - 1 + 8;
+template <int W> __device__ __forceinline__ void pool_dtile_w(const bf16_t* __restrict__ up, bf16_t* __restrict__ dp, int tp0, int nchunk) {
+    constexpr int NT = 16, NR = W - 1 + NT;
     const float iw = 1.f / (float)W;
-#pragma unroll 1
-    for (int c = 0; c < nchunk; ++c) {
-        u32x4 r[NR];
-        const int tpc = tp0 + 8 * c;
-#pragma unroll
-        for (int i = 0; i < NR; ++i) { int rel = 8 * c + i - (W - 1); rel = rel < -tp0 ? -tp0 : rel; r[i] = *(const u32x4*)(up + (ptrdiff_t)rel * B_WIDTH); }
-#pragma unroll
-        for (int i = 0; i < W - 1; ++i) { const bool ok = (tpc + i - (W - 1)) >= 0; r[i].x = ok ? r[i].x : 0u; r[i].y = ok ? r[i].y : 0u; r[i].z = ok ? r[i].z : 0u; r[i].w = ok ? r[i].w : 0u; }
-        float sm[8];
-#pragma unroll
-        for (int e = 0; e < 8; ++e) sm[e] = 0.f;
+    (void)nchunk;
+    u32x4 r[NR];
+#pragma unroll
+    for (int i = 0; i < NR; ++i) { int rel = i - (W - 1); rel = rel < -tp0 ? -tp0 : rel; r[i] = *(const u32x4*)(up + (ptrdiff_t)rel * B_WIDTH); }
+#pragma unroll
+    for (int i = 0; i < W - 1; ++i) { const bool ok = (tp0 + i - (W - 1)) >= 0; r[i].x = ok ? r[i].x : 0u; r[i].y = ok ? r[i].y : 0u; r[i].z = ok ? r[i].z : 0u; r[i].w = ok ? r[i].w : 0u; }
+    float sm[8];
+#pragma unroll
+    for (int e = 0; e < 8; ++e) sm[e] = 0.f;
 #define POOL_ACC(raw_, sgn_) do { sm[0] += sgn_ bflo(raw_.x); sm[1] += sgn_ bfhi(raw_.x); sm[2] += sgn_ bflo(raw_.y); sm[3] += sgn_ bfhi(raw_.y); sm[4] += sgn_ bflo(raw_.z); sm[5] += sgn_ bfhi(raw_.z); sm[6] += sgn_ bflo(raw_.w); sm[7] += sgn_ bfhi(raw_.w); } while (0)
 #pragma unroll
-        for (int i = 0; i < W - 1; ++i) POOL_ACC(r[i], +);
-#pragma unroll
-        for (int k = 0; k < 8; ++k) {
-            const u32x4 cur = r[W - 1 + k]; POOL_ACC(cur, +);
-            if (k > 0) POOL_ACC(r[k - 1], -);
-            const int tp = tpc + k; const float ic = (tp + 1 >= W) ? iw : 1.f / (float)(tp + 1);
-            u32x4 o; o.x = pk2(sm[0] * ic - bflo(cur.x), sm[1] * ic - bfhi(cur.x)); o.y = pk2(sm[2] * ic - bflo(cur.y), sm[3] * ic - bfhi(cur.y));
-            o.z = pk2(sm[4] * ic - bflo(cur.z), sm[5] * ic - bfhi(cur.z)); o.w = pk2(sm[6] * ic - bflo(cur.w), sm[7] * ic - bfhi(cur.w));
-            store16_wt(dp + (size_t)(8 * c + k) * B_GD, o);
-        }
+    for (int i = 0; i < W - 1; ++i) POOL_ACC(r[i], +);
+#pragma unroll
+    for (int k = 0; k < NT; ++k) {
+        const u32x4 cur = r[W - 1 + k]; POOL_ACC(cur, +);
+        if (k > 0) POOL_ACC(r[k - 1], -);
+        const int tp = tp0 + k; const float ic = (tp + 1 >= W) ? iw : 1.f / (float)(tp + 1);
+        u32x4 o; o.x = pk2(sm[0] * ic - bflo(cur.x), sm[1] * ic - bfhi(cur.x)); o.y = pk2(sm[2] * ic - bflo(cur.y), sm[3] * ic - bfhi(cur.y));
+        o.z = pk2(sm[4] * ic - bflo(cur.z), sm[5] * ic - bfhi(cur.z)); o.w = pk2(sm[6] * ic - bflo(cur.w), sm[7] * ic - bfhi(cur.w));
+        store16_wt(dp + (size_t)k * B_GD, o);
+    }
 #undef POOL_ACC
-    }
 }
 
 struct Frame {
@@ -614,6 +638,23 @@
 #pragma unroll
         for (int j = 0; j < 16; ++j) { const f32x4 gg = g[lane + 64 * j];
             o8[64 * j] = (unsigned long long)pk2(v[r][j].x * rs * gg.x, v[r][j].y * rs * gg.y) | ((unsigned long long)pk2(v[r][j].z * rs * gg.z, v[r][j].w * rs * gg.w) << 32); } }
+}
+
+template <int NR> __device__ __forceinline__ void x_rows_to_bf16_raw(const float* const (&xrow)[NR], bf16_t* const (&orow)[NR], float* const (&rsout)[NR], int lane) {
+    f32x4 v[NR][16];
+#pragma unroll
+    for (int r = 0; r < NR; ++r)
+#pragma unroll
+        for (int j = 0; j < 16; ++j) v[r][j] = __builtin_nontemporal_load((const f32x4*)xrow[r] + lane + 64 * j);
+#pragma unroll
+    for (int r = 0; r < NR; ++r) { float s = 0.f;
+#pragma unroll
+        for (int j = 0; j < 16; ++j) s += (v[r][j].x * v[r][j].x + v[r][j].y * v[r][j].y) + (v[r][j].z * v[r][j].z + v[r][j].w * v[r][j].w);
+        const float rs = rsqrtf(wave_sum_f(s) * (1.f / D_MODEL) + EPS);
+        if (lane == 0) *rsout[r] = rs;
+        unsigned long long* o8 = (unsigned long long*)orow[r] + lane;
+#pragma unroll
+        for (int j = 0; j < 16; ++j) o8[64 * j] = (unsigned long long)pk2(v[r][j].x, v[r][j].y) | ((unsigned long long)pk2(v[r][j].z, v[r][j].w) << 32); }
 }
 
 struct Args { const float* in[16]; float* out; unsigned char* ws; };
@@ -654,7 +695,7 @@
         constexpr int NITEMS = I_IN + I_OUT + 3 * I_XQ + I_XO + 4 * I_P;
         for (int it = F.gw; it < NITEMS; it += F.NGW) {
             int r = it;
-            if (r < I_IN) { p0_transpose_item(w_in, D_MODEL, IN_COLS, WinT, scr, r, lane); continue; } r -= I_IN;
+            if (r < I_IN) { p0_transpose_item(w_in, D_MODEL, IN_COLS, WinT, scr, r, lane, g_mix_pre); continue; } r -= I_IN;
             if (r < I_OUT) { p0_transpose_item(w_out, D_MODEL, D_MODEL, WoutT, scr, r, lane); continue; } r -= I_OUT;
             if (r < I_XQ) { p0_transpose_item(w_xq, D_MODEL, XA_WIDTH, WxqT, scr, r, lane, g_xa_pre); continue; } r -= I_XQ;
             if (r < I_XQ) { p0_transpose_item(w_xk, D_MODEL, XA_WIDTH, WxkT, scr, r, lane); continue; } r -= I_XQ;
@@ -669,7 +710,8 @@
         { const LAS f32x4* gx = (const LAS f32x4*)(F.lds + RING_OFF); const LAS f32x4* gm = gx + 1024;
           for (int m = 2 * F.gw; m < NTOK; m += 2 * F.NGW) {
               const float* const xr[2] = {x + (size_t)m * D_MODEL, x + (size_t)(m + 1) * D_MODEL}; bf16_t* const orow[2] = {H + (size_t)m * D_MODEL, H + (size_t)(m + 1) * D_MODEL};
-              rms_rows_to_bf16<2>(xr, gx, orow, lane); }
+              float* const rso[2] = {(float*)(ws + WS_RS0) + m, (float*)(ws + WS_RS0) + m + 1};
+              x_rows_to_bf16_raw<2>(xr, orow, rso, lane); }
           for (int m = F.gw; m < NMTOK; m += F.NGW) { const float* const xr[1] = {mem + (size_t)m * D_MODEL}; bf16_t* const orow[1] = {Mn + (size_t)m * D_MODEL}; rms_rows_to_bf16<1>(xr, gm, orow, lane); } }
     }
     PHASE_END()
@@ -678,6 +720,9 @@
     {
         ProjSched S; S.H = H; S.WinT = WinT; S.so.init(NTOK, IN_COLS, F.G, (int)blockIdx.x);
         EpiProj E; E.Qs = Qs; E.Kf = Kf; E.Vf = Vf; E.GA = GA; E.U = U; E.GB = GB;
+        { LAS float* rsl = (LAS float*)(F.lds + RING_BYTES + 16384); Order2 o0; S.so.next(0, o0);
+          const int tid = launder_i(F.tid); if (tid < 256) rsl[tid] = ((const float*)(ws + WS_RS0))[o0.pm * 256 + tid];
+          __syncthreads(); E.rsl = rsl; }
         pg8::Geom g; g.K = D_MODEL; g.lda = D_MODEL; g.ldb = D_MODEL;
         pg8::gemm_phase(F.lds + RING_OFF, g, S, E);
     }
@@ -693,16 +738,15 @@
             LAS float* btab = (LAS float*)(F.lds + BIAS_OFF);
 #define ATT_WAIT_V(n) asm volatile("s_waitcnt vmcnt(" #n ")" ::: "memory")
 #define ATT_BAR() do { asm volatile("s_waitcnt lgkmcnt(0)" ::: "memory"); __builtin_amdgcn_s_barrier(); asm volatile("" ::: "memory"); } while (0)
+            bf16x8 qf[8];
+#define ATT_LOADQ(ui_) do { const int u_ = (ui_), lq = launder_i(lane); \
+                const bf16_t* qp = Qs + ((size_t)(u_ >> 7) * SEQ + (2 * ((u_ >> 3) & 15) + ci) * CHUNK + 32 * qh + (lq & 31)) * A_WIDTH + (2 * (u_ & 7) + hh) * A_HD + 8 * (lq >> 5); \
+                _Pragma("unroll") for (int st = 0; st < 8; ++st) qf[st] = *(const bf16x8*)(qp + 16 * st); } while (0)
+            ATT_LOADQ((int)blockIdx.x);
             for (int ui = (int)blockIdx.x; ui < 512; ui += F.G) {
                 const int hp = ui & 7, cp = (ui >> 3) & 15, b = ui >> 7;
                 const int c0 = 2 * cp, h0 = 2 * hp, h = h0 + hh, c = c0 + ci;
                 const int kc_lo = c0 >= 8 ? c0 - 8 : 0, nst = 2 * (c0 + 2 - kc_lo);
-                for (int i = F.tid; i < 1536; i += NWAVES * 64) { const int e = i >= 768 ? 1 : 0, idx = 703 - (i - 768 * e); const float* rb = rel_bias + (h0 + e) * REL_SIZE;
-                    btab[i] = (idx < 0 || idx >= 640) ? -3.0e38f : (rb[idx < 191 ? idx : 191] - rb[191]) * 1.4426950408889634f; }
-                bf16x8 qf[8];
-                { const int lq = launder_i(lane); const bf16_t* qp = Qs + ((size_t)b * SEQ + c * CHUNK + 32 * qh + (lq & 31)) * A_WIDTH + h * A_HD + 8 * (lq >> 5);
-#pragma unroll
-                  for (int st = 0; st < 8; ++st) qf[st] = *(const bf16x8*)(qp + 16 * st); }
                 const bf16_t* src0 = (kvsel ? Vf : Kf) + ((size_t)(b * A_HEADS + h) * 64 + 2 * kc_lo) * 4096 + (4 * qh) * 512 + launder_i(lane) * 8;
                 const unsigned dst0 = (unsigned)(hh * 16384 + kvsel * 8192 + (4 * qh) * 1024);
                 const int nch = nst >> 1, rot = (c0 >= 8) ? (10 - kc_lo % 10) % 10 : 0;
@@ -710,6 +754,9 @@
 #define ATT_STAGE(s_) do { const bf16_t* sp_ = src0 + (size_t)ATT_VB(s_) * 4096; const unsigned d_ = (unsigned)(((s_) & 3) * 32768) + dst0; \
                     _Pragma("unroll") for (int i_ = 0; i_ < 4; ++i_) __builtin_amdgcn_global_load_lds((const unsigned*)(sp_ + i_ * 512), (LAS unsigned*)(ring + d_ + i_ * 1024), 16, 0, 0); } while (0)
                 ATT_STAGE(0); ATT_STAGE(1); ATT_STAGE(2);
+                if (ui == (int)blockIdx.x)
+                    for (int i = F.tid; i < 1536; i += NWAVES * 64) { const int e = i >= 768 ? 1 : 0, idx = 703 - (i - 768 * e); const float* rb = rel_bias + (h0 + e) * REL_SIZE;
+                        btab[i] = (idx < 0 || idx >= 640) ? -3.0e38f : (rb[idx < 191 ? idx : 191] - rb[191]) * 1.4426950408889634f; }
                 const LAS float* bp0 = btab + hh * 768 + 703 - (32 * qh + r32 + 575 - 4 * hi - 64 * (kc_lo - c + 8));
                 const int s_lo = (ci == 1 && c0 >= 8) ? 2 : 0, s_hi = (ci == 0) ? nst - 2 : nst;
                 const LAS float* bpm = btab + hh * 768;
@@ -774,6 +821,7 @@
 #undef ATT_CVT
 #undef ATT_MAX3
                 ATT_BAR();
+                if (ui + F.G < 512) ATT_LOADQ(ui + F.G);
                 const float inv = 1.f / (l_run + __shfl_xor(l_run, 32));
                 { LAS unsigned char* scw = ring + w * 16384 + r32 * 512;
 #pragma unroll
@@ -794,11 +842,13 @@
                       const f32x4 a0 = *(const LAS f32x4*)rp_, a1 = *(const LAS f32x4*)((const LAS unsigned char*)((unsigned)(size_t)rp_ ^ 16u));
                       u32x4 ov; ov.x = pg8::cvt_pk_bf16(a0[0] * bflo(gr[i].x), a0[1] * bfhi(gr[i].x)); ov.y = pg8::cvt_pk_bf16(a0[2] * bflo(gr[i].y), a0[3] * bfhi(gr[i].y));
                       ov.z = pg8::cvt_pk_bf16(a1[0] * bflo(gr[i].z), a1[1] * bfhi(gr[i].z)); ov.w = pg8::cvt_pk_bf16(a1[2] * bflo(gr[i].w), a1[3] * bfhi(gr[i].w));
-                      *(u32x4*)(yp + (size_t)(4 * i) * D_MODEL) = ov; } }
+                      store16_wt(yp + (size_t)(4 * i) * D_MODEL, ov); } }
                 asm volatile("s_waitcnt vmcnt(0)" ::: "memory");
                 ATT_BAR();
+                if (F.tid == 0) (void)xb_add((unsigned*)(ws + WS_CTL) + CW_FY + (b * 8 + (cp >> 1)) * 16, 1u);
             }
 #undef ATT_STAGE
+#undef ATT_LOADQ
 #undef ATT_VB
 #undef ATT_WAIT_V
 #undef ATT_BAR
@@ -822,6 +872,7 @@
         pg8::Geom g; g.K = B_GD; g.lda = B_GD; g.ldb = B_GD;
         for (int rep3_ = 0; rep3_ <= ((PROBE_MASK >> 15) & 1); ++rep3_)
         pg8::gemm_phase(F.lds + RING_OFF, g, S, E);
+        handoff_signal((unsigned*)(ws + WS_CTL) + CW_FY + (L & 31) * 16);
     }
     for (int rep2_ = 0; rep2_ <= ((PROBE_MASK >> 13) & 1); ++rep2_)
     {
@@ -829,11 +880,13 @@
         XkvEpi E; E.XS = XS;
         pg8::Geom g; g.K = 512; g.lda = D_MODEL; g.ldb = D_MODEL;
         pg8::gemm_phase(F.lds + RING_OFF, g, S, E);
-    }
-    PHASE_END()
+        { const int L = (int)blockIdx.x; handoff_signal((unsigned*)(ws + WS_CTL) + CW_FX + ((L >> 6) * 4 + ((L >> 3) & 3)) * 16); }
+    }
+    PHASE_END_NOBAR()
 
     PHASE_BEGIN(5)
     {
+        handoff_wait((unsigned*)(ws + WS_CTL) + CW_FX + ((int)blockIdx.x >> 4) * 16, 16u, (unsigned*)(ws + WS_CTL) + CW_BAR);
         const int tid = launder_i(F.tid);
         for (size_t i8 = (size_t)blockIdx.x * (NWAVES * 64) + tid; i8 < 2 * XF_ELEMS / 8; i8 += (size_t)F.G * (NWAVES * 64)) {
             const bf16_t* p = XS + i8 * 8;
@@ -849,8 +902,10 @@
         handoff_signal((unsigned*)(ws + WS_CTL) + CW_FKV + ((int)blockIdx.x >> 4) * 16);
     }
     {
+        { const int c = (int)blockIdx.x, pm0 = 4 * ((c & 7) >> 1) + (c >> 6); unsigned* fy = (unsigned*)(ws + WS_CTL) + CW_FY;
+          handoff_wait2(fy + pm0 * 16, 24u, fy + (16 + pm0) * 16, 24u, (unsigned*)(ws + WS_CTL) + CW_BAR); }
         PanelSched S; S.A = (const char*)YCAT; S.B = (const char*)WoutT; S.a_tile = (size_t)256 * D_MODEL * 2; S.b_tile = (size_t)256 * D_MODEL * 2; S.G = F.G; S.c = (int)blockIdx.x; S.perm = 1;
-        EpiX1 E; E.x = x; E.g = g_mix_post; E.X1b = X1b; E.rss1 = (float*)(ws + WS_CTL) + CW_RSS1; E.cnt1 = (unsigned*)(ws + WS_CTL) + CW_CNT1; E.rss2 = (float*)(ws + WS_CTL) + CW_RSS2; E.xl = (LAS float*)(F.lds + XCH_OFF); E.f3 = (unsigned*)(ws + WS_CTL) + CW_F3;
+        EpiX1 E; E.xb = H; E.g = g_mix_post; E.X1b = X1b; E.rss1 = (float*)(ws + WS_CTL) + CW_RSS1; E.cnt1 = (unsigned*)(ws + WS_CTL) + CW_CNT1; E.rss2 = (float*)(ws + WS_CTL) + CW_RSS2; E.xl = (LAS float*)(F.lds + XCH_OFF); E.f3 = (unsigned*)(ws + WS_CTL) + CW_F3;
         pg8::Geom g; g.K = D_MODEL; g.lda = D_MODEL; g.ldb = D_MODEL;
         pg8::gemm_phase(F.lds + RING_OFF, g, S, E);
     }
@@ -869,8 +924,7 @@
         const int L = (int)blockIdx.x, x = L & 7, j = L >> 3, pm = 4 * x + (j >> 3), pn = (j >> 1) & 3;
         unsigned* f5 = (unsigned*)(ws + WS_CTL) + CW_F5 + (pm * 4 + pn) * 16;
         handoff_signal(f5);
-        handoff_wait(f5, 2u, (unsigned*)(ws + WS_CTL) + CW_BAR);
-        handoff_wait((unsigned*)(ws + WS_CTL) + CW_FKV + ((pm >> 3) * 4 + pn) * 16, 16u, (unsigned*)(ws + WS_CTL) + CW_BAR);
+        handoff_wait2(f5, 2u, (unsigned*)(ws + WS_CTL) + CW_FKV + ((pm >> 3) * 4 + pn) * 16, 16u, (unsigned*)(ws + WS_CTL) + CW_BAR);
     }
 
     PHASE_BEGIN(8)
@@ -970,8 +1024,7 @@
         unsigned* f6 = (unsigned*)(ws + WS_CTL) + CW_F6;
         handoff_signal(f6 + (4 * (c & 7) + (c >> 6)) * 16);
         const int pm0 = 4 * ((c & 7) >> 1) + (c >> 6);
-        handoff_wait(f6 + pm0 * 16, 8u, (unsigned*)(ws + WS_CTL) + CW_BAR);
-        handoff_wait(f6 + (16 + pm0) * 16, 8u, (unsigned*)(ws + WS_CTL) + CW_BAR);
+        handoff_wait2(f6 + pm0 * 16, 8u, f6 + (16 + pm0) * 16, 8u, (unsigned*)(ws + WS_CTL) + CW_BAR);
     }
 
     PHASE_BEGIN(9)
```

Measured after the change: 1.176 ms, median of 2. Within noise of the previous version (-1.5%).
